# Optimization experiments

Measured on AMD Instinct MI355X. Metric: run time of the kernel, lower is better.

The kernel has to match this reference:

```python
"""Hybrid parallel-head-group backbone (DEPTH layers) for a flow-matching generator over latent tokens.

Inputs:
  x     (BATCH, SEQ, D_MODEL)      noisy latent tokens, flattened grid: row = t // GRID_W, col = t % GRID_W
  c     (BATCH, D_MODEL)           per-sample conditioning (timestep embedding + pooled condition)
  ctx   (BATCH, CTX_LEN, D_MODEL)  context tokens, an un-noised prefix through the same layer weights
  c_ctx (D_MODEL,)                 learned constant conditioning vector for context tokens
  per-layer weights stacked on a leading DEPTH axis.
Output: latent stream (BATCH, SEQ, D_MODEL).

Each layer: adaLN-modulated pre-RMSNorm -> single combined input projection whose columns are split into
three head groups (bidirectional gated DeltaNet | global GQA with 2-D axial rotary | windowed GQA with sinks),
concatenated into one output projection (gated residual); then an adaLN-modulated squared-ReLU MLP.
Context tokens read only context tokens; latent tokens read context and latent tokens.
"""
import math
import jax, jax.numpy as jnp
from jax import lax
import numpy as np

D_MODEL = 1024
BATCH = 8
SEQ = 2048
DEPTH = 2

GRID_W = 64
CTX_LEN = 256
HEAD_DIM = 64
ROT_PER_AXIS = HEAD_DIM // 2
ROPE_THETA = 10000.0
GDN_HEADS = 8
GDN_DK = 64
GDN_DV = 64
GDN_CONV = 5
GDN_CHUNK = 64
GA_HEADS = 4
GA_KV = 2
WA_HEADS = 4
WA_KV = 2
WINDOW = 128
Q_BLOCK = 128
D_FF = 4 * D_MODEL
N_MOD = 6
RMS_EPS = 1e-6
A_QKV = GDN_HEADS * (2 * GDN_DK + GDN_DV)
A_Z = GDN_HEADS * GDN_DV
A_GATES = 2 * GDN_HEADS
B_QKV = (GA_HEADS + 2 * GA_KV) * HEAD_DIM
C_QKV = (WA_HEADS + 2 * WA_KV) * HEAD_DIM
D_IN = A_QKV + A_Z + 2 * A_GATES + B_QKV + C_QKV
D_MIX = GDN_HEADS * GDN_DV + GA_HEADS * HEAD_DIM + WA_HEADS * HEAD_DIM


def rms_norm(x, g):
    xf = x.astype(jnp.float32)
    y = xf * lax.rsqrt(jnp.mean(jnp.square(xf), axis=-1, keepdims=True) + RMS_EPS)
    return (y * g.astype(jnp.float32)).astype(x.dtype)


def modulate(x, g, shift, scale):
    return rms_norm(x, g) * (1 + scale) + shift


def ada_mod(cond, w_mod, b_mod):
    return jnp.split(jax.nn.silu(cond) @ w_mod + b_mod, N_MOD, axis=-1)


def split_cols(p):
    sizes = (A_QKV, A_Z, A_GATES, A_GATES, B_QKV, C_QKV)
    offsets = [int(o) for o in np.cumsum(sizes)[:-1]]
    return jnp.split(p, offsets, axis=-1)


def l2_normalize(x):
    return x * lax.rsqrt(jnp.sum(jnp.square(x), axis=-1, keepdims=True) + 1e-6)


def short_conv(x, w):
    pad = GDN_CONV // 2
    t = x.shape[1]
    xp = jnp.pad(x, ((0, 0), (pad, pad), (0, 0)))
    return sum(xp[:, j:j + t] * w[j] for j in range(GDN_CONV))


def axial_rope_tables(rows, dtype):
    row = jnp.repeat(jnp.arange(rows, dtype=jnp.float32), GRID_W)
    col = jnp.tile(jnp.arange(GRID_W, dtype=jnp.float32), rows)
    half = ROT_PER_AXIS // 2
    inv_freq = ROPE_THETA ** (-jnp.arange(half, dtype=jnp.float32) / half)
    ang_r = row[:, None] * inv_freq
    ang_c = col[:, None] * inv_freq
    return tuple(a[:, None, :].astype(dtype) for a in
                 (jnp.cos(ang_r), jnp.sin(ang_r), jnp.cos(ang_c), jnp.sin(ang_c)))


def _rotate(x, cos, sin):
    x1, x2 = jnp.split(x, 2, axis=-1)
    return jnp.concatenate([x1 * cos - x2 * sin, x2 * cos + x1 * sin], axis=-1)


def apply_axial_rope(x, rope):
    cos_r, sin_r, cos_c, sin_c = rope
    return jnp.concatenate([_rotate(x[..., :ROT_PER_AXIS], cos_r, sin_r),
                            _rotate(x[..., ROT_PER_AXIS:], cos_c, sin_c)], axis=-1)


def gated_delta_chunked(q, k, v, g, beta, s0):
    """One direction of the gated delta rule S_t = a_t (I - b_t k_t k_t^T) S_{t-1} + b_t k_t v_t^T, o_t = S_t^T q_t,
    evaluated in chunks (WY form). q,k (B,T,H,DK) f32; v (B,T,H,DV); g (log decay), beta (B,T,H); s0 (B,H,DK,DV).
    q may be None: only the final state is returned."""
    b, t, h, dk = k.shape
    dv = v.shape[-1]
    n = t // GDN_CHUNK

    def chunks(a):
        a = a.reshape((b, n, GDN_CHUNK, h) + a.shape[3:])
        return jnp.moveaxis(a, (1, 3), (0, 2))

    kc, vc, gc, bc = chunks(k), chunks(v), chunks(g), chunks(beta)
    gcum = jnp.cumsum(gc, axis=-1)
    idx = jnp.arange(GDN_CHUNK)
    incl = idx[:, None] >= idx[None, :]
    decay = jnp.exp(jnp.where(incl, gcum[..., :, None] - gcum[..., None, :], -jnp.inf))
    kb = kc * bc[..., None]
    low = jnp.where(idx[:, None] > idx[None, :], jnp.einsum("nbhid,nbhjd->nbhij", kb, kc) * decay, 0.0)
    eye = jnp.eye(GDN_CHUNK, dtype=low.dtype)
    rhs = jnp.concatenate([vc * bc[..., None], kb * jnp.exp(gcum)[..., None]], axis=-1)
    sol = lax.linalg.triangular_solve(eye + low, rhs, left_side=True, lower=True, unit_diagonal=True)
    u, w = sol[..., :dv], sol[..., dv:]
    g_last = gcum[..., -1]
    k_end = kc * jnp.exp(g_last[..., None] - gcum)[..., None]

    def update(s, u_i, w_i, ke_i, gl_i):
        v_new = u_i - jnp.einsum("bhck,bhkv->bhcv", w_i, s)
        s_new = s * jnp.exp(gl_i)[..., None, None] + jnp.einsum("bhck,bhcv->bhkv", ke_i, v_new)
        return s_new, v_new

    if q is None:
        def step_state(s, xs):
            s_new, _ = update(s, *xs)
            return s_new, None
        s_fin, _ = lax.scan(step_state, s0, (u, w, k_end, g_last))
        return None, s_fin

    qc = chunks(q)
    intra = jnp.einsum("nbhid,nbhjd->nbhij", qc, kc) * decay
    q_dec = qc * jnp.exp(gcum)[..., None]

    def step(s, xs):
        u_i, w_i, ke_i, gl_i, q_i, a_i = xs
        s_new, v_new = update(s, u_i, w_i, ke_i, gl_i)
        o_i = jnp.einsum("bhck,bhkv->bhcv", q_i, s) + jnp.einsum("bhij,bhjv->bhiv", a_i, v_new)
        return s_new, o_i

    s_fin, o = lax.scan(step, s0, (u, w, k_end, g_last, q_dec, intra))
    return jnp.moveaxis(o, (0, 2), (1, 3)).reshape(b, t, h, dv), s_fin


def gdn_heads(qkv, beta_raw, alpha_raw, conv_w, a_log, dt_bias, with_q):
    b, t, _ = qkv.shape
    f32 = jnp.float32
    qkv = jax.nn.silu(short_conv(qkv, conv_w)).astype(f32)
    q, k, v = jnp.split(qkv, [GDN_HEADS * GDN_DK, 2 * GDN_HEADS * GDN_DK], axis=-1)
    k = l2_normalize(k.reshape(b, t, GDN_HEADS, GDN_DK))
    v = v.reshape(b, t, GDN_HEADS, GDN_DV)
    q = l2_normalize(q.reshape(b, t, GDN_HEADS, GDN_DK)) * GDN_DK ** -0.5 if with_q else None
    beta = jax.nn.sigmoid(beta_raw.astype(f32)).reshape(b, t, 2, GDN_HEADS)
    g = -jnp.exp(a_log.astype(f32)) * jax.nn.softplus(
        alpha_raw.astype(f32).reshape(b, t, 2, GDN_HEADS) + dt_bias.astype(f32))
    return q, k, v, g, beta


def direction_inputs(heads, d):
    q, k, v, g, beta = heads
    f = lambda a: None if a is None else (jnp.flip(a, axis=1) if d == 1 else a)
    return f(q), f(k), f(v), f(g[:, :, d]), f(beta[:, :, d])


def gated_out_norm(o, z, gain):
    b, t, h, dv = o.shape
    y = rms_norm(o, gain) * jax.nn.silu(z.reshape(b, t, h, dv).astype(jnp.float32))
    return y.reshape(b, t, h * dv).astype(z.dtype)


def gdn_mixer(a_qkv, a_z, a_beta, a_alpha, ca_qkv, ca_z, ca_beta, ca_alpha,
              conv_w, a_log, dt_bias, norm_g, need_ctx_out):
    lat = gdn_heads(a_qkv, a_beta, a_alpha, conv_w, a_log, dt_bias, True)
    ctxh = gdn_heads(ca_qkv, ca_beta, ca_alpha, conv_w, a_log, dt_bias, need_ctx_out)
    s0 = jnp.zeros((a_qkv.shape[0], GDN_HEADS, GDN_DK, GDN_DV), jnp.float32)
    o_lat, o_ctx = None, None
    for d in range(2):
        oc, sc = gated_delta_chunked(*direction_inputs(ctxh, d), s0)
        ol, _ = gated_delta_chunked(*direction_inputs(lat, d), sc)
        ol = jnp.flip(ol, axis=1) if d == 1 else ol
        o_lat = ol if o_lat is None else o_lat + ol
        if need_ctx_out:
            oc = jnp.flip(oc, axis=1) if d == 1 else oc
            o_ctx = oc if o_ctx is None else o_ctx + oc
    out = gated_out_norm(o_lat, a_z, norm_g)
    out_c = gated_out_norm(o_ctx, ca_z, norm_g) if need_ctx_out else None
    return out, out_c


def attn_heads(p, n_q, n_kv, qg, kg, rope, with_q):
    b, t, _ = p.shape
    q, k, v = jnp.split(p, [n_q * HEAD_DIM, (n_q + n_kv) * HEAD_DIM], axis=-1)
    k = rms_norm(k.reshape(b, t, n_kv, HEAD_DIM), kg)
    v = v.reshape(b, t, n_kv, HEAD_DIM)
    q = rms_norm(q.reshape(b, t, n_q, HEAD_DIM), qg) if with_q else None
    if rope is not None:
        k = apply_axial_rope(k, rope)
        q = apply_axial_rope(q, rope)
    return q, k, v


def global_gqa(q, k, v, qc, kc, vc):
    """Latent queries: one softmax over all latent keys + all context keys, swept in Q_BLOCK query blocks.
    Context queries (if given): softmax over context keys only."""
    b, t, hq, dh = q.shape
    hkv = k.shape[2]
    grp = hq // hkv
    scale = dh ** -0.5
    k_all = jnp.concatenate([k, kc], axis=1)
    v_all = jnp.concatenate([v, vc], axis=1)

    def block(qi):
        s = jnp.einsum("bqhgd,bkhd->bhgqk", qi, k_all).astype(jnp.float32) * scale
        p = jax.nn.softmax(s, axis=-1).astype(v_all.dtype)
        return jnp.einsum("bhgqk,bkhd->bqhgd", p, v_all)

    nb = t // Q_BLOCK
    qb = jnp.moveaxis(q.reshape(b, nb, Q_BLOCK, hkv, grp, dh), 1, 0)
    o = jnp.moveaxis(lax.map(block, qb), 0, 1).reshape(b, t, hq * dh)
    o_ctx = None
    if qc is not None:
        lc = qc.shape[1]
        s = jnp.einsum("bqhgd,bkhd->bhgqk", qc.reshape(b, lc, hkv, grp, dh), kc).astype(jnp.float32) * scale
        p = jax.nn.softmax(s, axis=-1).astype(vc.dtype)
        o_ctx = jnp.einsum("bhgqk,bkhd->bqhgd", p, vc).reshape(b, lc, hq * dh)
    return o, o_ctx


def window_gqa(q, k, v, qc, kc, vc, sink):
    """Latent queries: one softmax over latent keys with |i-j| <= WINDOW (banded blocks), all context keys,
    and a learned per-head sink logit. Context queries (if given): context keys + sink."""
    b, t, hq, dh = q.shape
    hkv = k.shape[2]
    grp = hq // hkv
    scale = dh ** -0.5
    f32 = jnp.float32
    nb = t // Q_BLOCK
    wb = WINDOW // Q_BLOCK
    nkb = 2 * wb + 1
    pad = ((0, 0), (wb * Q_BLOCK, wb * Q_BLOCK), (0, 0), (0, 0))

    def band(a):
        ap = jnp.pad(a, pad).reshape(b, nb + 2 * wb, Q_BLOCK, hkv, dh)
        return jnp.concatenate([ap[:, j:j + nb] for j in range(nkb)], axis=2)

    kw, vw = band(k), band(v)
    qi = jnp.arange(Q_BLOCK)
    kj = jnp.arange(nkb * Q_BLOCK) - wb * Q_BLOCK
    kpos = jnp.arange(nb)[:, None] * Q_BLOCK + kj[None, :]
    valid = (jnp.abs(kj[None, :] - qi[:, None]) <= WINDOW)[None] & ((kpos >= 0) & (kpos < t))[:, None, :]
    qb = q.reshape(b, nb, Q_BLOCK, hkv, grp, dh)
    s_win = jnp.einsum("bnqhgd,bnkhd->bnhgqk", qb, kw).astype(f32) * scale
    s_win = jnp.where(valid[None, :, None, None], s_win, -jnp.inf)
    s_ctx = jnp.einsum("bnqhgd,bchd->bnhgqc", qb, kc).astype(f32) * scale
    sink_col = jnp.broadcast_to(sink.astype(f32).reshape(hkv, grp, 1), s_win.shape[:-1])[..., None]
    p = jax.nn.softmax(jnp.concatenate([s_win, s_ctx, sink_col], axis=-1), axis=-1).astype(v.dtype)
    kwn = kw.shape[2]
    lc = kc.shape[1]
    o = (jnp.einsum("bnhgqk,bnkhd->bnqhgd", p[..., :kwn], vw)
         + jnp.einsum("bnhgqc,bchd->bnqhgd", p[..., kwn:kwn + lc], vc)).reshape(b, t, hq * dh)
    o_ctx = None
    if qc is not None:
        s = jnp.einsum("bqhgd,bkhd->bhgqk", qc.reshape(b, lc, hkv, grp, dh), kc).astype(f32) * scale
        sc = jnp.broadcast_to(sink.astype(f32).reshape(hkv, grp, 1), s.shape[:-1])[..., None]
        pc = jax.nn.softmax(jnp.concatenate([s, sc], axis=-1), axis=-1).astype(vc.dtype)
        o_ctx = jnp.einsum("bhgqk,bkhd->bqhgd", pc[..., :lc], vc).reshape(b, lc, hq * dh)
    return o, o_ctx


def sq_relu_mlp(h, w1, w2):
    return jnp.square(jax.nn.relu(h @ w1)) @ w2


def hybrid_layer(x, cx, cond, cond_ctx, rope, w_mod, b_mod, g_attn, w_in, gdn_conv_w, gdn_a_log,
                 gdn_dt_bias, gdn_norm_g, ga_q_norm_g, ga_k_norm_g, wa_q_norm_g, wa_k_norm_g, wa_sink,
                 w_out, g_mlp, w_mlp_in, w_mlp_out, need_ctx_out):
    sh_a, sc_a, gt_a, sh_m, sc_m, gt_m = ada_mod(cond, w_mod, b_mod)
    csh_a, csc_a, cgt_a, csh_m, csc_m, cgt_m = ada_mod(cond_ctx, w_mod, b_mod)
    a_qkv, a_z, a_beta, a_alpha, b_qkv, c_qkv = split_cols(modulate(x, g_attn, sh_a, sc_a) @ w_in)
    ca_qkv, ca_z, ca_beta, ca_alpha, cb_qkv, cc_qkv = split_cols(modulate(cx, g_attn, csh_a, csc_a) @ w_in)
    o_a, oc_a = gdn_mixer(a_qkv, a_z, a_beta, a_alpha, ca_qkv, ca_z, ca_beta, ca_alpha,
                          gdn_conv_w, gdn_a_log, gdn_dt_bias, gdn_norm_g, need_ctx_out)
    q, k, v = attn_heads(b_qkv, GA_HEADS, GA_KV, ga_q_norm_g, ga_k_norm_g, rope, True)
    qc, kc, vc = attn_heads(cb_qkv, GA_HEADS, GA_KV, ga_q_norm_g, ga_k_norm_g, None, need_ctx_out)
    o_b, oc_b = global_gqa(q, k, v, qc, kc, vc)
    q, k, v = attn_heads(c_qkv, WA_HEADS, WA_KV, wa_q_norm_g, wa_k_norm_g, rope, True)
    qc, kc, vc = attn_heads(cc_qkv, WA_HEADS, WA_KV, wa_q_norm_g, wa_k_norm_g, None, need_ctx_out)
    o_c, oc_c = window_gqa(q, k, v, qc, kc, vc, wa_sink)
    x = x + gt_a * (jnp.concatenate([o_a, o_b, o_c], axis=-1) @ w_out)
    x = x + gt_m * sq_relu_mlp(modulate(x, g_mlp, sh_m, sc_m), w_mlp_in, w_mlp_out)
    if need_ctx_out:
        cx = cx + cgt_a * (jnp.concatenate([oc_a, oc_b, oc_c], axis=-1) @ w_out)
        cx = cx + cgt_m * sq_relu_mlp(modulate(cx, g_mlp, csh_m, csc_m), w_mlp_in, w_mlp_out)
    return x, cx


def setup_inputs(seed: int = 0) -> dict:
    key = jax.random.key(seed)
    ks = jax.random.split(key, 24)
    f32 = jnp.float32
    L = DEPTH

    def nrm(k, shape, scale):
        return jax.random.normal(k, shape, f32) * scale

    def gain(k, shape):
        return 1.0 + 0.02 * jax.random.normal(k, shape, f32)

    dt = jnp.exp(jax.random.uniform(ks[10], (L, 2, GDN_HEADS), f32, math.log(1e-3), math.log(1e-1)))
    return {
        "x": nrm(ks[0], (BATCH, SEQ, D_MODEL), 1.0),
        "c": nrm(ks[1], (BATCH, D_MODEL), 1.0),
        "ctx": nrm(ks[2], (BATCH, CTX_LEN, D_MODEL), 1.0),
        "c_ctx": nrm(ks[3], (D_MODEL,), 1.0),
        "w_mod": nrm(ks[4], (L, D_MODEL, N_MOD * D_MODEL), 0.5 * D_MODEL ** -0.5),
        "b_mod": nrm(ks[5], (L, N_MOD * D_MODEL), 0.01),
        "g_attn": gain(ks[6], (L, D_MODEL)),
        "w_in": nrm(ks[7], (L, D_MODEL, D_IN), D_MODEL ** -0.5),
        "gdn_conv_w": nrm(ks[8], (L, GDN_CONV, A_QKV), GDN_CONV ** -0.5),
        "gdn_a_log": jnp.log(jax.random.uniform(ks[9], (L, 2, GDN_HEADS), f32, 1.0, 16.0)),
        "gdn_dt_bias": dt + jnp.log(-jnp.expm1(-dt)),
        "gdn_norm_g": gain(ks[11], (L, GDN_DV)),
        "ga_q_norm_g": gain(ks[12], (L, HEAD_DIM)),
        "ga_k_norm_g": gain(ks[13], (L, HEAD_DIM)),
        "wa_q_norm_g": gain(ks[14], (L, HEAD_DIM)),
        "wa_k_norm_g": gain(ks[15], (L, HEAD_DIM)),
        "wa_sink": nrm(ks[16], (L, WA_HEADS), 1.0),
        "w_out": nrm(ks[17], (L, D_MIX, D_MODEL), D_MIX ** -0.5),
        "g_mlp": gain(ks[18], (L, D_MODEL)),
        "w_mlp_in": nrm(ks[19], (L, D_MODEL, D_FF), D_MODEL ** -0.5),
        "w_mlp_out": nrm(ks[20], (L, D_FF, D_MODEL), D_FF ** -0.5),
    }


def reference(x, c, ctx, c_ctx, w_mod, b_mod, g_attn, w_in, gdn_conv_w, gdn_a_log, gdn_dt_bias,
              gdn_norm_g, ga_q_norm_g, ga_k_norm_g, wa_q_norm_g, wa_k_norm_g, wa_sink, w_out, g_mlp,
              w_mlp_in, w_mlp_out):
    t = x.shape[1]
    rows = t // GRID_W
    rope = axial_rope_tables(rows, x.dtype)
    cond = c[:, None, :]
    cond_ctx = c_ctx[None, None, :]
    cx = ctx
    for l in range(DEPTH):
        x, cx = hybrid_layer(x, cx, cond, cond_ctx, rope, w_mod[l], b_mod[l], g_attn[l], w_in[l],
                             gdn_conv_w[l], gdn_a_log[l], gdn_dt_bias[l], gdn_norm_g[l],
                             ga_q_norm_g[l], ga_k_norm_g[l], wa_q_norm_g[l], wa_k_norm_g[l], wa_sink[l],
                             w_out[l], g_mlp[l], w_mlp_in[l], w_mlp_out[l], l < DEPTH - 1)
    return x
```

## Files before the change

### kernel.hip

```cpp
#include <hip/hip_runtime.h>
#include <cstdio>
#include <cstdint>

#define GAS __attribute__((address_space(1)))
#define LAS __attribute__((address_space(3)))
typedef unsigned short bf16;
typedef short bf16x8 __attribute__((ext_vector_type(8)));
typedef float f32x4 __attribute__((ext_vector_type(4)));
typedef float f32x16 __attribute__((ext_vector_type(16)));
typedef unsigned v4u __attribute__((ext_vector_type(4)));
typedef GAS unsigned gu32;
#define RLX_AGENT __ATOMIC_RELAXED, __HIP_MEMORY_SCOPE_AGENT
#define LDS_WAIT() asm volatile("s_waitcnt lgkmcnt(0)" ::: "memory")

#ifndef MK_ONE_LAUNCH
#define MK_ONE_LAUNCH 1
#endif
#ifndef DUP
#define DUP -1
#endif
#ifndef MIXER_IN_MAIN
#define MIXER_IN_MAIN 1
#endif
constexpr int NWAVES = 8, NTHREADS = NWAVES * 64;

constexpr int DM = 1024, NB = 8, SEQ = 2048, CTXL = 256, TPB = SEQ + CTXL, NT = NB * TPB;
constexpr int NL = 2, DIN = 3104, NP = 3072, DFF = 4096, NMODC = 6 * DM;
constexpr int GH = 8;
constexpr float RMS_EPS = 1e-6f;
constexpr float C2 = 0.125f * 1.4426950408889634f;
constexpr float LOG2E = 1.4426950408889634f;
constexpr int PC_Z = 1536, PC_B = 2048, PC_C = 2560;
constexpr int NPHASES = 1 + 9 * NL;

constexpr size_t MiB = 1u << 20;
constexpr size_t WS_CTL = 0, CTL_ZERO_BYTES = 1 * MiB;
constexpr size_t WS_MOD = 1 * MiB;
constexpr size_t WS_ROPE = WS_MOD + 512 * 1024;
constexpr size_t WS_WIN = 2 * MiB;
constexpr int NPG = NP + 256;
constexpr size_t WS_WOUT = WS_WIN + (size_t)NPG * DM * 2;
constexpr size_t WS_W1 = WS_WOUT + (size_t)DM * DM * 2;
constexpr size_t WS_W2 = WS_W1 + (size_t)DFF * DM * 2;
constexpr size_t WS_XSC = 27 * MiB;
constexpr size_t WS_ACT = 35 * MiB;
constexpr size_t WS_G = 71 * MiB;
constexpr size_t WS_P = 74 * MiB;
constexpr size_t WS_OG = 182 * MiB;
constexpr size_t WS_H = 74 * MiB;
constexpr size_t WS_SLAB = 218 * MiB;
constexpr size_t WS_END = 254 * MiB;
static_assert(WS_H + (size_t)NT * DFF * 2 <= WS_SLAB && WS_SLAB + (size_t)128 * 65536 * 4 <= WS_END, "slabs");
static_assert(WS_W2 + (size_t)DM * DFF * 2 <= WS_XSC, "weights");
static_assert(WS_H + (size_t)NT * DFF * 2 <= WS_END && WS_OG + (size_t)2 * NT * 512 * 4 <= WS_END, "ws map");
constexpr int CW_BAR = 4096;

constexpr int LDS_BYTES = 147456;
constexpr int MISC_OFF = LDS_BYTES - 512;
static_assert(134912 <= MISC_OFF, "GDN LDS map");

__device__ __forceinline__ unsigned f2bf(float f) { unsigned u = __builtin_bit_cast(unsigned, f); return (u + 0x7fffu + ((u >> 16) & 1u)) >> 16; }
__device__ __forceinline__ unsigned pk2(float lo, float hi) { return f2bf(lo) | (f2bf(hi) << 16); }
__device__ __forceinline__ float bf2f(bf16 v) { return __builtin_bit_cast(float, (unsigned)v << 16); }
__device__ __forceinline__ float bfs2f(short v) { return __builtin_bit_cast(float, ((unsigned)(unsigned short)v) << 16); }
__device__ __forceinline__ float lane_xor(float v, int o, int lane) { return __builtin_bit_cast(float, __builtin_amdgcn_ds_bpermute((lane ^ o) << 2, __builtin_bit_cast(int, v))); }
__device__ __forceinline__ float wave_sum_l(float v, int lane) {
#pragma unroll
    for (int o = 1; o < 64; o <<= 1) v += lane_xor(v, o, lane);
    return v;
}
__device__ __forceinline__ float wave_max_l(float v, int lane) {
#pragma unroll
    for (int o = 1; o < 64; o <<= 1) v = fmaxf(v, lane_xor(v, o, lane));
    return v;
}
#define wave_sum(v) wave_sum_l((v), c.lane)
#define wave_max(v) wave_max_l((v), c.lane)
__device__ __forceinline__ float siluf(float v) { return v / (1.f + __expf(-v)); }

#define XB_TMO      128
#define XB_XCNT(j)  (256  + 64 * (j))
#define XB_XSUB(j)  (1280 + 64 * (j))
#define XB_XGEN(j)  (2304 + 64 * (j))
#define XB_TOP      3328
#define XB_TOPGEN   3392
#define XCD_BAR_WORDS 3456
#define XB_SPIN_CAP (1u << 22)
__device__ __forceinline__ unsigned xb_ld(unsigned* p)              { return __hip_atomic_load(p, __ATOMIC_RELAXED, __HIP_MEMORY_SCOPE_AGENT); }
__device__ __forceinline__ unsigned xb_add(unsigned* p, unsigned v) { return __hip_atomic_fetch_add(p, v, __ATOMIC_RELAXED, __HIP_MEMORY_SCOPE_AGENT); }
__device__ __forceinline__ unsigned xb_xcc_id() { return (unsigned)__builtin_amdgcn_s_getreg((3 << 11) | 20) & 0xFu; }
#define XB_SPIN(cond, bar) do { unsigned _sp = 0; while (cond) { __builtin_amdgcn_s_sleep(1); \
    if ((++_sp & 255u) == 0u) { if (xb_ld(&(bar)[XB_TMO])) break; if (_sp > XB_SPIN_CAP) { atomicAdd(&(bar)[XB_TMO], 1u); break; } } } } while (0)
struct XcdBarrier { unsigned* bar; unsigned x; volatile LAS unsigned* st; };
__device__ __forceinline__ XcdBarrier xcd_barrier_post(unsigned* bar, volatile LAS unsigned* st, bool leader) {
    XcdBarrier b; b.bar = bar; b.x = xb_xcc_id(); b.st = st;
    if (leader) (void)xb_add(&bar[XB_XCNT(b.x)], 1u);
    return b;
}
__device__ __forceinline__ void xcd_barrier_complete(unsigned* bar, unsigned x, unsigned& nloc, unsigned& nx) {
    const unsigned G = gridDim.x * gridDim.y * gridDim.z;
    unsigned sum, cnt, mine, sp = 0u;
    for (;;) {
        sum = 0u; cnt = 0u; mine = 0u;
#pragma unroll 1
        for (unsigned j = 0; j < 16; ++j) { const unsigned c = xb_ld(&bar[XB_XCNT(j)]); sum += c; cnt += (c > 0u) ? 1u : 0u; mine = (j == x) ? c : mine; }
        if (sum == G) break;
        __builtin_amdgcn_s_sleep(1);
        if ((++sp & 255u) == 0u) { if (xb_ld(&bar[XB_TMO])) break; if (sp > XB_SPIN_CAP) { atomicAdd(&bar[XB_TMO], 1u); break; } }
    }
    nloc = mine > 0u ? mine : 1u; nx = cnt > 0u ? cnt : 1u;
}
__device__ __forceinline__ void xcd_barrier(const XcdBarrier& b, bool leader) {
    asm volatile("s_waitcnt vmcnt(0)" ::: "memory");
    __syncthreads();
    if (leader) {
        unsigned* bar = b.bar; asm volatile("" : "+s"(bar));
        __builtin_amdgcn_s_waitcnt(0);
        unsigned nloc = b.st[0], nx = b.st[1];
        if (nloc == 0u) { xcd_barrier_complete(bar, b.x, nloc, nx); b.st[0] = nloc; b.st[1] = nx; }
        const unsigned old = xb_add(&bar[XB_XSUB(b.x)], 1u);
        const unsigned gen = old / nloc;
        if (old + 1u == (gen + 1u) * nloc) {
            __builtin_amdgcn_fence(__ATOMIC_RELEASE, "agent");
            asm volatile("s_waitcnt vmcnt(0)" ::: "memory");
            const unsigned og = xb_add(&bar[XB_TOP], 1u);
            const unsigned tg = og / nx;
            if (og + 1u == (tg + 1u) * nx) xb_add(&bar[XB_TOPGEN], 1u);
            else XB_SPIN(xb_ld(&bar[XB_TOPGEN]) == tg, bar);
            __builtin_amdgcn_fence(__ATOMIC_ACQUIRE, "agent");
            xb_add(&bar[XB_XGEN(b.x)], 1u);
            asm volatile("s_waitcnt vmcnt(0)" ::: "memory");
        } else {
            XB_SPIN(xb_ld(&bar[XB_XGEN(b.x)]) == gen, bar);
            __builtin_amdgcn_fence(__ATOMIC_ACQUIRE, "agent");
            asm volatile("s_waitcnt vmcnt(0)" ::: "memory");
        }
    }
    __syncthreads();
}

struct Args { const float* in[21]; float* out; unsigned char* ws; int ph_lo, ph_hi, li, pad; };
struct Ctx {
    LAS unsigned char* lds;
    int tid, lane, wave, G, bx, gw, NGW;
    const __attribute__((address_space(4))) Args* A;
};
#define c_in(i)  (c.A->in[i])
#define c_out    (c.A->out)
#define c_Win_t  ((bf16*)(c.A->ws + WS_WIN))
#define c_Wout_t ((bf16*)(c.A->ws + WS_WOUT))
#define c_W1_t   ((bf16*)(c.A->ws + WS_W1))
#define c_W2_t   ((bf16*)(c.A->ws + WS_W2))
#define c_ACT    ((bf16*)(c.A->ws + WS_ACT))
#define c_P      ((bf16*)(c.A->ws + WS_P))
#define c_H      ((bf16*)(c.A->ws + WS_H))
#define c_XSC    ((float*)(c.A->ws + WS_XSC))
#define c_Gt     ((float*)(c.A->ws + WS_G))
#define c_OG     ((float*)(c.A->ws + WS_OG))
#define c_MOD    ((float*)(c.A->ws + WS_MOD))
#define c_ROPE   ((float*)(c.A->ws + WS_ROPE))
__device__ __forceinline__ float* xs_row(const Ctx& c, int R) {
    const int b = R / TPB, tp = R - b * TPB;
    return tp < CTXL ? c_XSC + ((size_t)(b * CTXL + tp) << 10) : c_out + ((size_t)(b * SEQ + tp - CTXL) << 10);
}
__device__ __forceinline__ const float* in_row(const Ctx& c, int R) {
    const int b = R / TPB, tp = R - b * TPB;
    return tp < CTXL ? c_in(2) + ((size_t)(b * CTXL + tp) << 10) : c_in(0) + ((size_t)(b * SEQ + tp - CTXL) << 10);
}
__device__ __forceinline__ int mod_row(int R) { const int b = R / TPB, tp = R - b * TPB; return tp < CTXL ? 8 : b; }

__device__ __forceinline__ void transpose_item(const float* W, int K, int N, bf16* WT, int k0, int n0, int n0d, LAS float* scr, int lane) {
#pragma unroll 8
    for (int i = 0; i < 32; ++i) { const int kk = 2 * i + (lane >> 5); scr[kk * 33 + (lane & 31)] = W[(size_t)(k0 + kk) * N + n0 + (lane & 31)]; }
    LDS_WAIT(); asm volatile("" ::: "memory");
    const int cch = lane & 7;
#pragma unroll
    for (int j = 0; j < 4; ++j) { const int n = (lane >> 3) + 8 * j; const LAS float* s = scr + (8 * cch) * 33 + n;
        v4u o; o.x = pk2(s[0 * 33], s[1 * 33]); o.y = pk2(s[2 * 33], s[3 * 33]); o.z = pk2(s[4 * 33], s[5 * 33]); o.w = pk2(s[6 * 33], s[7 * 33]);
        *(GAS v4u*)(WT + (size_t)(n0d + n) * K + k0 + 8 * cch) = o; }
    LDS_WAIT(); asm volatile("" ::: "memory");
}
__device__ __forceinline__ void conv_weights(Ctx& c, int l) {
    LAS float* scr = (LAS float*)(c.lds + c.wave * 16384);
    constexpr int I_IN = 16 * 97, I_O = 16 * 32, I_1 = 16 * 128, I_2 = 64 * 32, NITEMS = I_IN + I_O + I_1 + I_2;
    const float* w_in = c_in(7) + (size_t)l * DM * DIN; const float* w_out = c_in(17) + (size_t)l * DM * DM;
    const float* w1 = c_in(19) + (size_t)l * DM * DFF; const float* w2 = c_in(20) + (size_t)l * DFF * DM;
    { unsigned zu_ = 0u; asm volatile("" : "+v"(zu_));
      for (int i = c.gw * 64 + c.lane; i < (NPG - DIN) * DM / 8; i += c.NGW * 64) ((v4u*)(c_Win_t + (size_t)DIN * DM))[i] = (v4u){zu_, zu_, zu_, zu_}; }
    for (int it = c.gw; it < NITEMS; it += c.NGW) {
        int r = it;
        if (r < I_IN) { const int kb = r / 97, nb = r % 97; const int nbd = nb < 64 ? nb : (nb == 64 ? 96 : nb - 1);
            transpose_item(w_in, DM, DIN, c_Win_t, 64 * kb, 32 * nb, 32 * nbd, scr, c.lane); continue; } r -= I_IN;
        if (r < I_O) { const int kb = r / 32, nb = r % 32; transpose_item(w_out, DM, DM, c_Wout_t, 64 * kb, 32 * nb, 32 * nb, scr, c.lane); continue; } r -= I_O;
        if (r < I_1) { const int kb = r / 128, nb = r % 128; transpose_item(w1, DM, DFF, c_W1_t, 64 * kb, 32 * nb, 32 * nb, scr, c.lane); continue; } r -= I_1;
        { const int kb = r / 32, nb = r % 32; transpose_item(w2, DFF, DM, c_W2_t, 64 * kb, 32 * nb, 32 * nb, scr, c.lane); }
    }
}
__device__ __forceinline__ void ada_mod_phase(Ctx& c) {
    LAS float* scond = (LAS float*)c.lds; LAS float* red = scond + 9 * 1024;
    if (c.bx < 192) {
        for (int i = c.tid; i < 9 * 1024; i += NTHREADS) { const int r = i >> 10, k = i & 1023; const float v = r < 8 ? c_in(1)[r * 1024 + k] : c_in(3)[k]; scond[i] = siluf(v); }
        __syncthreads();
        for (int u = c.bx; u < 192; u += c.G) {
            const int l = u / 96, cg = u % 96, col = cg * 64 + c.lane;
            const float* w = c_in(4) + (size_t)l * DM * NMODC + col;
            float acc[9];
#pragma unroll
            for (int r = 0; r < 9; ++r) acc[r] = 0.f;
            const int k0 = c.wave * 128;
#pragma unroll 4
            for (int k = k0; k < k0 + 128; ++k) { const float wv = w[(size_t)k * NMODC];
#pragma unroll
                for (int r = 0; r < 9; ++r) acc[r] += scond[r * 1024 + k] * wv; }
#pragma unroll
            for (int r = 0; r < 9; ++r) red[(c.wave * 9 + r) * 64 + c.lane] = acc[r];
            __syncthreads();
            for (int i = c.tid; i < 576; i += NTHREADS) { const int r = i >> 6, ln = i & 63; float s = 0.f;
#pragma unroll
                for (int w8 = 0; w8 < 8; ++w8) s += red[(w8 * 9 + r) * 64 + ln];
                const int cc = cg * 64 + ln; c_MOD[(size_t)(l * 9 + r) * NMODC + cc] = s + c_in(5)[l * NMODC + cc]; }
            __syncthreads();
        }
    }
    const int gid = c.bx * NTHREADS + c.tid;
    if (gid < 96 * 16) { const int pos = gid >> 4, i = gid & 15; const float inv = powf(10000.f, -(float)i / 16.f);
        const float p = (float)(pos < 32 ? pos : pos - 32); const float a = p * inv; c_ROPE[2 * gid] = cosf(a); c_ROPE[2 * gid + 1] = sinf(a); }
}

__device__ __forceinline__ void norm_phase(Ctx& c, int l, int which  ) {
    const float* g = (which == 0 ? c_in(6) : c_in(18)) + l * DM;
    const bool skip_ctx = (which == 1 && l == NL - 1);
    for (int R = c.gw; R < NT; R += c.NGW) {
        const int b = R / TPB, tp = R - b * TPB;
        if (skip_ctx && tp < CTXL) continue;
        const bool first = (l == 0 && which == 0);
        const float* src = first ? in_row(c, R) : xs_row(c, R);
        const f32x4* xr = (const f32x4*)src + c.lane;
        f32x4 v[4]; float ss = 0.f;
#pragma unroll
        for (int j = 0; j < 4; ++j) v[j] = xr[64 * j];
        if (which == 0 && l > 0 && tp < CTXL) {
            const float* gm = c_MOD + (size_t)((l - 1) * 9 + 8) * NMODC + 5 * DM; const float* slab = (const float*)(c.A->ws + WS_SLAB);
#pragma unroll
            for (int j = 0; j < 4; ++j) { const float* sp = slab + ((size_t)((b * 4 + j) * 4) << 16) + tp * 256 + 4 * c.lane; f32x4 a = *(const f32x4*)sp;
#pragma unroll
                for (int ks = 1; ks < 4; ++ks) a += *(const f32x4*)(sp + ((size_t)ks << 16));
                v[j] = v[j] + *(const f32x4*)(gm + 4 * c.lane + 256 * j) * a; ((f32x4*)xs_row(c, R) + c.lane)[64 * j] = v[j]; } }
#pragma unroll
        for (int j = 0; j < 4; ++j) ss += (v[j].x * v[j].x + v[j].y * v[j].y) + (v[j].z * v[j].z + v[j].w * v[j].w);
        if (first) { f32x4* xo = (f32x4*)xs_row(c, R) + c.lane;
#pragma unroll
            for (int j = 0; j < 4; ++j) xo[64 * j] = v[j]; }
        const float rstd = rsqrtf(wave_sum(ss) * (1.f / DM) + RMS_EPS);
        const int rb = tp < CTXL ? 8 : b;
        const float* mrow = c_MOD + (size_t)(l * 9 + rb) * NMODC + (which == 0 ? 0 : 3 * DM);
        unsigned long long* o8 = (unsigned long long*)(c_ACT + (size_t)R * DM) + c.lane;
#pragma unroll
        for (int j = 0; j < 4; ++j) { const int col = 4 * c.lane + 256 * j;
            const f32x4 gg = *(const f32x4*)(g + col), sh = *(const f32x4*)(mrow + col), sc = *(const f32x4*)(mrow + DM + col);
            const float y0 = v[j].x * rstd * gg.x * (1.f + sc.x) + sh.x, y1 = v[j].y * rstd * gg.y * (1.f + sc.y) + sh.y;
            const float y2 = v[j].z * rstd * gg.z * (1.f + sc.z) + sh.z, y3 = v[j].w * rstd * gg.w * (1.f + sc.w) + sh.w;
            o8[64 * j] = (unsigned long long)pk2(y0, y1) | ((unsigned long long)pk2(y2, y3) << 32); }
    }
}

template <class Epi>
__device__ __forceinline__ void gemm_naive(const Ctx& c, const bf16* A, const bf16* Bt, int M, int N, int K, const Epi& E, bool skip_ctx) {
    const int nN = N / 32, nM = M / 64, r = c.lane & 31, h = c.lane >> 5;
    for (int u = c.gw; u < nM * nN; u += c.NGW) {
        const int mt = u / nN, nt = u - mt * nN, row0 = mt * 64, col0 = nt * 32;
        if (skip_ctx && (row0 % TPB) < CTXL) continue;
        const bf16* a0 = A + (size_t)(row0 + r) * K + 8 * h; const bf16* a1 = a0 + (size_t)32 * K; const bf16* b0 = Bt + (size_t)(col0 + r) * K + 8 * h;
        f32x16 c0, c1;
#pragma unroll
        for (int i = 0; i < 16; ++i) { c0[i] = 0.f; c1[i] = 0.f; }
#pragma unroll 4
        for (int k = 0; k < K; k += 16) {
            const bf16x8 fa0 = *(const bf16x8*)(a0 + k), fa1 = *(const bf16x8*)(a1 + k), fb = *(const bf16x8*)(b0 + k);
            c0 = __builtin_amdgcn_mfma_f32_32x32x16_bf16(fa0, fb, c0, 0, 0, 0);
            c1 = __builtin_amdgcn_mfma_f32_32x32x16_bf16(fa1, fb, c1, 0, 0, 0);
        }
        E(c0, row0, col0 + r, h); E(c1, row0 + 32, col0 + r, h);
    }
}
struct EpiInProj { bf16* P; float* G;
    __device__ __forceinline__ void operator()(const f32x16& a, int row0, int col, int h) const {
#pragma unroll
        for (int i = 0; i < 16; ++i) { const int row = row0 + (i & 3) + 8 * (i >> 2) + 4 * h;
            if (col < NP) P[(size_t)row * NP + col] = (bf16)f2bf(a[i]); else G[(size_t)row * 32 + (col - NP)] = a[i]; } } };
struct EpiGates { float* G;
    __device__ __forceinline__ void operator()(const f32x16& a, int row0, int col, int h) const {
#pragma unroll
        for (int i = 0; i < 16; ++i) { const int row = row0 + (i & 3) + 8 * (i >> 2) + 4 * h; G[(size_t)row * 32 + col] = a[i]; } } };
struct EpiResid { const Ctx* c; const float* gate;
    __device__ __forceinline__ void operator()(const f32x16& a, int row0, int col, int h) const {
#pragma unroll
        for (int i = 0; i < 16; ++i) { const int row = row0 + (i & 3) + 8 * (i >> 2) + 4 * h;
            float* xr = xs_row(*c, row); const float gt = gate[(size_t)mod_row(row) * NMODC + col]; xr[col] += gt * a[i]; } } };
struct EpiRelu2 { bf16* H;
    __device__ __forceinline__ void operator()(const f32x16& a, int row0, int col, int h) const {
#pragma unroll
        for (int i = 0; i < 16; ++i) { const int row = row0 + (i & 3) + 8 * (i >> 2) + 4 * h; const float v = fmaxf(a[i], 0.f); H[(size_t)row * DFF + col] = (bf16)f2bf(v * v); } } };

namespace pg8 {
#define PG8_LAS __attribute__((address_space(3)))
typedef unsigned short bf16_t;
typedef short bf16x8 __attribute__((ext_vector_type(8)));
typedef float f32x4 __attribute__((ext_vector_type(4)));
typedef unsigned u32x4 __attribute__((ext_vector_type(4)));
constexpr int BM = 256, BK = 64, HALF = 128, HTB = HALF * BK * 2  , STAGE_BYTES = 8 * HTB, NXCD = 8, WGM = 8;

__host__ __device__ __forceinline__ int lds_byte(int r, int c) { const int st = (r >> 4) * 2 + (c >> 5), rr = r & 15, cc = c & 31, ob = rr * 64 + cc * 2; return st * 1024 + (ob ^ (((ob >> 9) & 1) << 5)); }
__host__ __device__ __forceinline__ void stage_rc(int b, int& R, int& C) { const int st = b / 1024, sb = b % 1024, swz = sb ^ (((sb >> 9) & 1) << 5); R = (st >> 1) * 16 + swz / 64; C = (st & 1) * 32 + (swz % 64) / 2; }
__host__ __device__ __forceinline__ int perm32(int rho) { const int n = rho >> 4, i = rho & 15; return 8 * (i >> 2) + 4 * n + (i & 3); }

struct Unit { int pm, pn, koff; };
struct Gemm { const bf16_t* A; const bf16_t* Bt; int M, N, K, ld; };

struct StaticOrder {
    int nM, nN, nwg, G, c;
    __host__ __device__ void init(int M, int N, int G_, int c_) { nM = M / BM; nN = N / BM; nwg = nM * nN; G = G_; c = c_; }
    __host__ __device__ bool next(int i, Unit& u) const {
        const long L = (long)i * G + c; if (L >= nwg) return false;
        int wgid = (int)L; { const int q = nwg / NXCD, r = nwg % NXCD, xcd = wgid % NXCD, off = wgid / NXCD; wgid = (xcd < r ? xcd * (q + 1) : r * (q + 1) + (xcd - r) * q) + off; }
        const int nig = WGM * nN, gid = wgid / nig, fm = gid * WGM, gsz = (nM - fm) < WGM ? (nM - fm) : WGM;
        u.pm = fm + ((wgid % nig) % gsz); u.pn = (wgid % nig) / gsz; u.koff = 0; return true;
    }
    __device__ __forceinline__ void a_ready(const Unit&) const {}
    __device__ __forceinline__ void done(const Unit&) const {}
};

__device__ __forceinline__ unsigned cvt_pk_bf16(float lo, float hi) { unsigned r; asm volatile("v_cvt_pk_bf16_f32 %0, %1, %2" : "=v"(r) : "v"(lo), "v"(hi)); return r; }
template <int ACT  > struct EpiBf16 {
    static constexpr bool PERM = true, AFTER_DRAIN = false; static_assert(ACT == 0 || ACT == 2, "EpiBf16: ACT is 0 (none) or 2 (squared relu)");
    bf16_t* O; int ldc; const float* bias; int split_cols; size_t split_stride; float scale0;
    __device__ __forceinline__ void operator()(const f32x4 (&acc)[2][2][4][2], const Unit& u, int wr, int wc, int fr, int fq) const {
        const int row0 = u.pm * BM + wr * 64 + fr; int colt = u.pn * BM; bf16_t* base = O;
        float sc = 1.f; if (split_cols) { const int t = colt / split_cols; base += (size_t)t * split_stride; colt -= t * split_cols; if (t == 0) sc = scale0; }
        const int col0 = colt + wc * 32 + 8 * fq, bcol0 = u.pn * BM + wc * 32 + 8 * fq;
        f32x4 bv[2][2]; float zf_ = 0.f; asm volatile("" : "+v"(zf_)); const f32x4 z4_ = (f32x4){zf_, zf_, zf_, zf_};
#pragma unroll
        for (int bj = 0; bj < 2; ++bj)
#pragma unroll
            for (int n = 0; n < 2; ++n) bv[bj][n] = bias ? *(const f32x4*)(bias + bcol0 + bj * HALF + 4 * n) : z4_;
#pragma unroll
        for (int ai = 0; ai < 2; ++ai)
#pragma unroll
            for (int m = 0; m < 4; ++m) { bf16_t* rowp = base + (size_t)(row0 + ai * HALF + m * 16) * ldc + col0;
#pragma unroll
                for (int bj = 0; bj < 2; ++bj) { f32x4 v0 = acc[ai][bj][m][0] + bv[bj][0], v1 = acc[ai][bj][m][1] + bv[bj][1];
                    if (ACT == 2) { v0 = __builtin_elementwise_max(v0, z4_); v1 = __builtin_elementwise_max(v1, z4_); v0 = v0 * v0; v1 = v1 * v1; }
                    v0 = v0 * sc; v1 = v1 * sc; u32x4 w; w.x = cvt_pk_bf16(v0[0], v0[1]); w.y = cvt_pk_bf16(v0[2], v0[3]); w.z = cvt_pk_bf16(v1[0], v1[1]); w.w = cvt_pk_bf16(v1[2], v1[3]);
                    *(u32x4*)(rowp + bj * HALF) = w; } }
    }
};

struct EpiInProjG {
    static constexpr bool PERM = true, AFTER_DRAIN = false;
    bf16_t* P; float* G;
    __device__ __forceinline__ void operator()(const f32x4 (&acc)[2][2][4][2], const Unit& u, int wr, int wc, int fr, int fq) const {
        const int row0 = u.pm * BM + wr * 64 + fr;
        if (u.pn < 12) {
            const int col0 = u.pn * BM + wc * 32 + 8 * fq;
#pragma unroll
            for (int ai = 0; ai < 2; ++ai)
#pragma unroll
                for (int m = 0; m < 4; ++m) { bf16_t* rowp = P + (size_t)(row0 + ai * HALF + m * 16) * 3072 + col0;
#pragma unroll
                    for (int bj = 0; bj < 2; ++bj) { const f32x4 v0 = acc[ai][bj][m][0], v1 = acc[ai][bj][m][1];
                        u32x4 w; w.x = cvt_pk_bf16(v0[0], v0[1]); w.y = cvt_pk_bf16(v0[2], v0[3]); w.z = cvt_pk_bf16(v1[0], v1[1]); w.w = cvt_pk_bf16(v1[2], v1[3]);
                        *(u32x4*)(rowp + bj * HALF) = w; } }
        } else if (wc == 0) {
#pragma unroll
            for (int ai = 0; ai < 2; ++ai)
#pragma unroll
                for (int m = 0; m < 4; ++m) { float* gp = G + (size_t)(row0 + ai * HALF + m * 16) * 32 + 8 * fq; *(f32x4*)gp = acc[ai][0][m][0]; *(f32x4*)(gp + 4) = acc[ai][0][m][1]; }
        }
    }
};
struct EpiGateRes {
    static constexpr bool PERM = false, AFTER_DRAIN = false;
    float* xsc; float* out; const float* gate;
    __device__ __forceinline__ void operator()(const f32x4 (&acc)[2][2][4][2], const Unit& u, int wr, int wc, int fr, int fq) const {
        const int b = u.pm / 9, seg = u.pm - 9 * b;
        float* base = seg == 0 ? xsc + ((size_t)(b * 256) << 10) : out + ((size_t)(b * 2048 + (seg - 1) * 256) << 10);
        const float* grow = gate + (size_t)(seg == 0 ? 8 : b) * 6144;
        const int col0 = u.pn * BM + wc * 32 + 4 * fq;
        f32x4 gv[2][2];
#pragma unroll
        for (int bj = 0; bj < 2; ++bj)
#pragma unroll
            for (int n = 0; n < 2; ++n) gv[bj][n] = *(const f32x4*)(grow + col0 + bj * HALF + n * 16);
#pragma unroll
        for (int ai = 0; ai < 2; ++ai)
#pragma unroll
            for (int m = 0; m < 4; ++m) { float* rowp = base + (size_t)(ai * HALF + wr * 64 + m * 16 + fr) * 1024 + col0;
#pragma unroll
                for (int bj = 0; bj < 2; ++bj)
#pragma unroll
                    for (int n = 0; n < 2; ++n) { f32x4* p = (f32x4*)(rowp + bj * HALF + n * 16); *p = *p + gv[bj][n] * acc[ai][bj][m][n]; }
                if (m & 1) asm volatile("" ::: "memory"); }
    }
};
struct CtxSplitOrder {
    int G, c, NS, kslice;
    __device__ void init(int G_, int c_, int NS_, int K) { G = G_; c = c_; NS = NS_; kslice = K / NS_; }
    __device__ bool next(int i, Unit& u) const { const int L = i * G + c; if (L >= 32 * NS) return false; const int t = L / NS, ks = L - t * NS; u.pm = 9 * (t >> 2); u.pn = t & 3; u.koff = ks * kslice; return true; }
    __device__ __forceinline__ void a_ready(const Unit&) const {}
    __device__ __forceinline__ void done(const Unit&) const {}
};
struct EpiSlab {
    static constexpr bool PERM = false, AFTER_DRAIN = false;
    float* slab; int NS, kslice;
    __device__ __forceinline__ void operator()(const f32x4 (&acc)[2][2][4][2], const Unit& u, int wr, int wc, int fr, int fq) const {
        float* base = slab + ((size_t)(((u.pm / 9) * 4 + u.pn) * NS + u.koff / kslice) << 16);
        const int col0 = wc * 32 + 4 * fq;
#pragma unroll
        for (int ai = 0; ai < 2; ++ai)
#pragma unroll
            for (int m = 0; m < 4; ++m) { float* rowp = base + (ai * HALF + wr * 64 + m * 16 + fr) * 256 + col0;
#pragma unroll
                for (int bj = 0; bj < 2; ++bj)
#pragma unroll
                    for (int n = 0; n < 2; ++n) *(f32x4*)(rowp + bj * HALF + n * 16) = acc[ai][bj][m][n]; }
    }
};
struct RowOrder {
    StaticOrder so; bool lat_only;
    __device__ void init(int N, int G_, int c_, bool lat) { lat_only = lat; so.init(lat ? 16384 : 18432, N, G_, c_); }
    __device__ bool next(int i, Unit& u) const { if (!so.next(i, u)) return false; if (lat_only) u.pm = 9 * (u.pm >> 3) + 1 + (u.pm & 7); return true; }
    __device__ __forceinline__ void a_ready(const Unit&) const {}
    __device__ __forceinline__ void done(const Unit&) const {}
};
template <class Epi, class Sched, bool ALIGN_EPI = false, bool SP2 = false>
__device__ __forceinline__ void gemm_phase(PG8_LAS unsigned char* lds, const Gemm g, const Sched& S, const Epi& E, const int tid) {
    const int wid = __builtin_amdgcn_readfirstlane(tid >> 6), lane = tid & 63, wr = wid >> 2, wc = wid & 3, fr = lane & 15, fq = lane >> 4;
    const int K = g.ld, nt = g.K / BK;
    float zf_ = 0.f; asm volatile("" : "+v"(zf_));
    unsigned voffA[2], voffB[2];
#pragma unroll
    for (int i = 0; i < 2; ++i) { int R, C; stage_rc(tid * 16 + i * 8192, R, C); const int Rb = Epi::PERM ? ((R & ~31) + perm32(R & 31)) : R;
        voffA[i] = (unsigned)(R * K + C) * 2u; voffB[i] = (unsigned)(Rb * K + C) * 2u; }
    const size_t kstep = (size_t)(BK * 2);
    const size_t hstep = (size_t)HALF * K * 2;
    const size_t tstep = 2 * hstep;
    const unsigned ldsw = (unsigned)wid * 1024u;
    const int aoff = lds_byte(wr * 64 + fr, fq * 8), boff = lds_byte(wc * 32 + fr, fq * 8);
#define PG8_SA(b, h) (((b) * 2 + (h)) * HTB)
#define PG8_SB(b, h) ((4 + (b) * 2 + (h)) * HTB)
#define PG8_STAGE(bufoff, gbase, voff) do { _Pragma("unroll") for (int _i = 0; _i < 2; ++_i) \
        __builtin_amdgcn_global_load_lds((const unsigned*)((const char*)(gbase) + (voff)[_i]), (PG8_LAS unsigned*)(lds + (bufoff) + ldsw + _i * 8192), 16, 0, 0); } while (0)
#define PG8_LDA(dst, b, h) do { _Pragma("unroll") for (int m = 0; m < 4; ++m) _Pragma("unroll") for (int k = 0; k < 2; ++k) dst[m][k] = *(const PG8_LAS bf16x8*)(lds + PG8_SA(b, h) + aoff + m * 2048 + k * 1024); } while (0)
#define PG8_LDB(dst, b, h) do { _Pragma("unroll") for (int n = 0; n < 2; ++n) _Pragma("unroll") for (int k = 0; k < 2; ++k) dst[n][k] = *(const PG8_LAS bf16x8*)(lds + PG8_SB(b, h) + boff + n * 2048 + k * 1024); } while (0)
#define PG8_MMA(ai, bj, At, Bt) do { __builtin_amdgcn_s_setprio(1); _Pragma("unroll") for (int m = 0; m < 4; ++m) _Pragma("unroll") for (int n = 0; n < 2; ++n) _Pragma("unroll") for (int k = 0; k < 2; ++k) \
        acc[ai][bj][m][n] = __builtin_amdgcn_mfma_f32_16x16x32_bf16(Bt[n][k], At[m][k], acc[ai][bj][m][n], 0, 0, 0); __builtin_amdgcn_s_setprio(0); } while (0)
#define PG8_WAIT_V(n) asm volatile("s_waitcnt vmcnt(" #n ")" ::: "memory")
#define PG8_WAIT_L(n) asm volatile("s_waitcnt lgkmcnt(" #n ")" ::: "memory")
#define PG8_BAR __builtin_amdgcn_s_barrier()
#define PG8_SCHED __builtin_amdgcn_sched_barrier(0)
    Unit cur, nxt; int ui = 0;
    if (!S.next(0, cur)) return;
    f32x4 acc[2][2][4][2];
#pragma unroll
    for (int a = 0; a < 2; ++a)
#pragma unroll
        for (int b = 0; b < 2; ++b)
#pragma unroll
            for (int m = 0; m < 4; ++m)
#pragma unroll
                for (int n = 0; n < 2; ++n) acc[a][b][m][n] = (f32x4){zf_, zf_, zf_, zf_};
    bf16x8 At[4][2], B0[2][2], B1[2][2];
    const char* cA = (const char*)g.A + (size_t)cur.pm * tstep + (size_t)cur.koff * 2; const char* cB = (const char*)g.Bt + (size_t)cur.pn * tstep + (size_t)cur.koff * 2;
    S.a_ready(cur);
    if constexpr (SP2) {
        PG8_STAGE(PG8_SB(0, 0), cB, voffB); PG8_STAGE(PG8_SB(0, 1), cB + hstep, voffB); PG8_STAGE(PG8_SA(0, 0), cA, voffA); PG8_STAGE(PG8_SA(0, 1), cA + hstep, voffA);
        if (wr == 1) PG8_BAR;
        PG8_WAIT_V(2); PG8_BAR;
        PG8_STAGE(PG8_SB(1, 0), cB + kstep, voffB); PG8_STAGE(PG8_SA(1, 0), cA + kstep, voffA); PG8_STAGE(PG8_SB(1, 1), cB + hstep + kstep, voffB);
        PG8_WAIT_V(6); PG8_BAR;
    } else {
        PG8_STAGE(PG8_SB(0, 0), cB, voffB); PG8_STAGE(PG8_SA(0, 0), cA, voffA); PG8_STAGE(PG8_SB(0, 1), cB + hstep, voffB); PG8_STAGE(PG8_SA(0, 1), cA + hstep, voffA);
        if (wr == 1) PG8_BAR;
        PG8_WAIT_V(4); PG8_BAR;
        PG8_STAGE(PG8_SB(1, 0), cB + kstep, voffB); PG8_STAGE(PG8_SA(1, 0), cA + kstep, voffA); PG8_STAGE(PG8_SB(1, 1), cB + hstep + kstep, voffB);
        PG8_WAIT_V(6); PG8_BAR;
    }
    for (;;) {
        const bool has_next = S.next(ui + 1, nxt);
        const char* nA = has_next ? (const char*)g.A + (size_t)nxt.pm * tstep + (size_t)nxt.koff * 2 : cA; const char* nB = has_next ? (const char*)g.Bt + (size_t)nxt.pn * tstep + (size_t)nxt.koff * 2 : cB;
        for (int t = 0; t < nt; t += 2) {
            const bool last = (t == nt - 2);
            const char* a1 = cA + (size_t)(t + 1) * kstep;
            const char* a2 = last ? nA : cA + (size_t)(t + 2) * kstep; const char* b2 = last ? nB : cB + (size_t)(t + 2) * kstep;
            const char* a3 = a2 + kstep; const char* b3 = b2 + kstep;
            if (last && has_next) S.a_ready(nxt);
            if constexpr (SP2) {
            PG8_LDB(B0, 0, 0); PG8_LDB(B1, 0, 1); PG8_SCHED; PG8_LDA(At, 0, 0); PG8_STAGE(PG8_SA(1, 1), a1 + hstep, voffA);
            PG8_WAIT_V(8); PG8_WAIT_L(0); PG8_BAR; PG8_MMA(0, 0, At, B0); PG8_MMA(0, 1, At, B1); PG8_BAR; PG8_SCHED;
            PG8_LDA(At, 0, 1); PG8_STAGE(PG8_SB(0, 0), b2, voffB); PG8_STAGE(PG8_SB(0, 1), b2 + hstep, voffB); PG8_STAGE(PG8_SA(0, 0), a2, voffA);
            PG8_WAIT_V(8); PG8_WAIT_L(0); PG8_BAR; PG8_MMA(1, 0, At, B0); PG8_MMA(1, 1, At, B1); PG8_BAR; PG8_SCHED;
            PG8_LDB(B0, 1, 0); PG8_LDB(B1, 1, 1); PG8_SCHED; PG8_LDA(At, 1, 0); PG8_STAGE(PG8_SA(0, 1), a2 + hstep, voffA);
            PG8_WAIT_V(8); PG8_WAIT_L(0); PG8_BAR; PG8_MMA(0, 0, At, B0); PG8_MMA(0, 1, At, B1); PG8_BAR; PG8_SCHED;
            PG8_LDA(At, 1, 1); PG8_STAGE(PG8_SB(1, 0), b3, voffB); PG8_STAGE(PG8_SB(1, 1), b3 + hstep, voffB); PG8_STAGE(PG8_SA(1, 0), a3, voffA);
            PG8_WAIT_V(8); PG8_WAIT_L(0); PG8_BAR; PG8_MMA(1, 0, At, B0); PG8_MMA(1, 1, At, B1); PG8_BAR; PG8_SCHED;
            } else {
            PG8_LDB(B0, 0, 0); PG8_SCHED; PG8_LDA(At, 0, 0); PG8_STAGE(PG8_SA(1, 1), a1 + hstep, voffA);
            PG8_WAIT_L(8); PG8_BAR; PG8_WAIT_L(0); PG8_MMA(0, 0, At, B0); PG8_BAR; PG8_SCHED;
            PG8_LDB(B1, 0, 1); PG8_STAGE(PG8_SB(0, 0), b2, voffB);
            PG8_BAR; PG8_WAIT_L(0); PG8_MMA(0, 1, At, B1); PG8_BAR;
            PG8_LDA(At, 0, 1); PG8_STAGE(PG8_SA(0, 0), a2, voffA);
            PG8_BAR; PG8_WAIT_L(0); PG8_MMA(1, 0, At, B0); PG8_BAR; PG8_SCHED;
            PG8_STAGE(PG8_SB(0, 1), b2 + hstep, voffB);
            PG8_WAIT_V(6); PG8_BAR; PG8_MMA(1, 1, At, B1); PG8_BAR;
            PG8_LDB(B0, 1, 0); PG8_SCHED; PG8_LDA(At, 1, 0); PG8_STAGE(PG8_SA(0, 1), a2 + hstep, voffA);
            PG8_WAIT_L(8); PG8_BAR; PG8_WAIT_L(0); PG8_MMA(0, 0, At, B0); PG8_BAR; PG8_SCHED;
            PG8_LDB(B1, 1, 1); PG8_STAGE(PG8_SB(1, 0), b3, voffB);
            PG8_BAR; PG8_WAIT_L(0); PG8_MMA(0, 1, At, B1); PG8_BAR;
            PG8_LDA(At, 1, 1); PG8_STAGE(PG8_SA(1, 0), a3, voffA);
            PG8_BAR; PG8_WAIT_L(0); PG8_MMA(1, 0, At, B0); PG8_BAR; PG8_SCHED;
            PG8_STAGE(PG8_SB(1, 1), b3 + hstep, voffB);
            PG8_WAIT_V(6); PG8_BAR; PG8_MMA(1, 1, At, B1); PG8_BAR;
            }
        }
        if constexpr (ALIGN_EPI) { if (wr == 0) PG8_BAR; }
        if constexpr (!Epi::AFTER_DRAIN) { E(acc, cur, wr, wc, fr, fq); S.done(cur); }
        if (!has_next) break;
#pragma unroll
        for (int a = 0; a < 2; ++a)
#pragma unroll
            for (int b = 0; b < 2; ++b)
#pragma unroll
                for (int m = 0; m < 4; ++m)
#pragma unroll
                    for (int n = 0; n < 2; ++n) acc[a][b][m][n] = (f32x4){zf_, zf_, zf_, zf_};
        cur = nxt; cA = nA; cB = nB; ++ui;
        if constexpr (ALIGN_EPI) { if (wr == 1) PG8_BAR; }
    }
    PG8_WAIT_V(0);
    if constexpr (!ALIGN_EPI) { if (wr == 0) PG8_BAR; }
    PG8_BAR;
    if constexpr (Epi::AFTER_DRAIN) { E.fused(acc, cur, wr, wc, fr, fq, lds, wid, lane); S.done(cur); }
#undef PG8_SA
#undef PG8_SB
#undef PG8_STAGE
#undef PG8_LDA
#undef PG8_LDB
#undef PG8_MMA
#undef PG8_WAIT_V
#undef PG8_WAIT_L
#undef PG8_BAR
#undef PG8_SCHED
}
}

__device__ __forceinline__ void attn_prep_phase(Ctx& c, int l, const bool dry = false) {
    const float* gq_b = c_in(12) + l * 64; const float* gk_b = c_in(13) + l * 64; const float* gq_c = c_in(14) + l * 64; const float* gk_c = c_in(15) + l * 64;
    const float* rope = c_ROPE; bf16* P = c_P; const int lane = c.lane;
    for (int it = c.gw; it < NT / 2; it += c.NGW) {
        bf16x8 raw[3];
#pragma unroll
        for (int k = 0; k < 3; ++k) { const int ch = lane + 64 * k, row = ch >= 96, cr = ch - 96 * row, rng = cr >= 48, cc = cr - 48 * rng;
            raw[k] = *(const bf16x8*)(P + (size_t)(2 * it + row) * NP + (rng ? PC_C : PC_B) + cc * 8); }
#pragma unroll
        for (int k = 0; k < 3; ++k) { const int ch = lane + 64 * k, row = ch >= 96, cr = ch - 96 * row, rng = cr >= 48, cc = cr - 48 * rng, jj = cc >> 3, p = cc & 7;
            const int R = 2 * it + row; const int tp = R % TPB; const bool isq = jj < 4;
            const float* gn = (rng ? (isq ? gq_c : gk_c) : (isq ? gq_b : gk_b)) + 8 * p;
            float x[8], ss = 0.f;
#pragma unroll
            for (int e = 0; e < 8; ++e) { x[e] = bfs2f(raw[k][e]); ss += x[e] * x[e]; }
            ss += lane_xor(ss, 1, lane); ss += lane_xor(ss, 2, lane); ss += lane_xor(ss, 4, lane);
            const float rstd = rsqrtf(ss * (1.f / 64.f) + RMS_EPS);
            const f32x4 g0 = *(const f32x4*)gn, g1 = *(const f32x4*)(gn + 4);
            float y[8];
#pragma unroll
            for (int e = 0; e < 8; ++e) y[e] = x[e] * rstd * (e < 4 ? g0[e] : g1[e - 4]);
            if (tp >= CTXL) { const int t = tp - CTXL; const int pos = p < 4 ? (t >> 6) : 32 + (t & 63);
                const float* rt = rope + 2 * (pos * 16 + 8 * (p & 1));
                const f32x4 r0 = *(const f32x4*)rt, r1 = *(const f32x4*)(rt + 4), r2 = *(const f32x4*)(rt + 8), r3 = *(const f32x4*)(rt + 12);
                const float cs[8] = {r0[0], r0[2], r1[0], r1[2], r2[0], r2[2], r3[0], r3[2]}, sn[8] = {r0[1], r0[3], r1[1], r1[3], r2[1], r2[3], r3[1], r3[3]};
#pragma unroll
                for (int e = 0; e < 8; ++e) { const float partner = lane_xor(y[e], 2, lane); y[e] = (p & 2) ? (y[e] * cs[e] + partner * sn[e]) : (y[e] * cs[e] - partner * sn[e]); } }
            const float sc = isq ? C2 : 1.f;
            v4u o; o.x = pk2(y[0] * sc, y[1] * sc); o.y = pk2(y[2] * sc, y[3] * sc); o.z = pk2(y[4] * sc, y[5] * sc); o.w = pk2(y[6] * sc, y[7] * sc);
            if (dry) o = __builtin_bit_cast(v4u, raw[k]);
            *(v4u*)(P + (size_t)R * NP + (rng ? PC_C : PC_B) + cc * 8) = o; }
    }
}

__device__ __forceinline__ void gdn_naive_unit(Ctx& c, int l, int u, LAS float* kq  ) {
    const int d = u & 1, h = (u >> 1) & 7, b = u >> 4, lane = c.lane;
    const float* cw = c_in(8) + (size_t)l * 5 * 1536;
    LAS float* wts = kq + 128;
#pragma unroll
    for (int j = 0; j < 5; ++j) { wts[(3 * j) * 64 + lane] = cw[j * 1536 + h * 64 + lane]; wts[(3 * j + 1) * 64 + lane] = cw[j * 1536 + 512 + h * 64 + lane]; wts[(3 * j + 2) * 64 + lane] = cw[j * 1536 + 1024 + h * 64 + lane]; }
    LDS_WAIT(); asm volatile("" ::: "memory");
    const float Aexp = __expf(c_in(9)[l * 16 + d * 8 + h]), dtb = c_in(10)[l * 16 + d * 8 + h];
    float S[64];
#pragma unroll
    for (int i = 0; i < 64; ++i) S[i] = 0.f;
    float* og = c_OG + (size_t)d * NT * 512;
    for (int seg = 0; seg < 2; ++seg) {
        const int len = seg ? SEQ : CTXL, base = b * TPB + (seg ? CTXL : 0);
        for (int i = 0; i < len; ++i) {
            const int t = d ? len - 1 - i : i; const int R = base + t;
            float qc = 0.f, kc = 0.f, vc = 0.f;
#pragma unroll
            for (int j = 0; j < 5; ++j) { const int tt = t + j - 2;
                if (tt >= 0 && tt < len) { const bf16* pr = c_P + (size_t)(base + tt) * NP + h * 64 + lane;
                    qc += wts[(3 * j) * 64 + lane] * bf2f(pr[0]); kc += wts[(3 * j + 1) * 64 + lane] * bf2f(pr[512]); vc += wts[(3 * j + 2) * 64 + lane] * bf2f(pr[1024]); } }
            qc = siluf(qc); kc = siluf(kc); vc = siluf(vc);
            const float q = qc * rsqrtf(wave_sum(qc * qc) + 1e-6f) * 0.125f, k = kc * rsqrtf(wave_sum(kc * kc) + 1e-6f);
            const float braw = c_Gt[(size_t)R * 32 + d * 8 + h], araw = c_Gt[(size_t)R * 32 + 16 + d * 8 + h] + dtb;
            const float beta = 1.f / (1.f + __expf(-braw));
            const float sp = araw > 20.f ? araw : log1pf(__expf(araw));
            const float a = __expf(-Aexp * sp);
            kq[lane] = k; kq[64 + lane] = q;
            LDS_WAIT(); asm volatile("" ::: "memory");
            float kS = 0.f;
#pragma unroll
            for (int i2 = 0; i2 < 64; ++i2) { S[i2] *= a; kS += kq[i2] * S[i2]; }
            const float vn = beta * (vc - kS);
            float o = 0.f;
#pragma unroll
            for (int i2 = 0; i2 < 64; ++i2) { S[i2] += kq[i2] * vn; o += kq[64 + i2] * S[i2]; }
            og[(size_t)R * 512 + h * 64 + lane] = o;
            LDS_WAIT(); asm volatile("" ::: "memory");
        }
    }
}

__device__ __forceinline__ void attn_naive_unit(Ctx& c, int l, int u, LAS float* sc  ) {
    const int typ = u & 1, hq = (u >> 1) & 3, R = u >> 3; const int lane = c.lane;
    const int b = R / TPB, tp = R - b * TPB; const bool isctx = tp < CTXL;
    if (isctx && l == NL - 1) return;
    const int pc = typ ? PC_C : PC_B, hkv = hq >> 1;
    const int tq = tp - CTXL;
    LAS float* qs = sc + 2304;
    qs[lane] = bf2f(c_P[(size_t)R * NP + pc + hq * 64 + lane]);
    LDS_WAIT(); asm volatile("" ::: "memory");
    float qv[64];
#pragma unroll
    for (int i = 0; i < 64; ++i) qv[i] = qs[i];
    int lo = CTXL, hi = CTXL;
    if (!isctx) { if (typ == 0) { lo = CTXL; hi = TPB; } else { lo = CTXL + (tq - 128 > 0 ? tq - 128 : 0); hi = CTXL + (tq + 128 < SEQ - 1 ? tq + 128 : SEQ - 1) + 1; } }
    const int nkA = CTXL, nkB = hi - lo, nk = nkA + nkB;
    const bf16* Kb = c_P + (size_t)b * TPB * NP + pc + 256 + hkv * 64;
    const bf16* Vb = Kb + 128;
    float mx = -INFINITY;
    for (int j0 = 0; j0 < nk; j0 += 64) {
        const int j = j0 + lane; float s = -INFINITY;
        if (j < nk) { const int kr = j < nkA ? j : lo + (j - nkA); const bf16x8* kp = (const bf16x8*)(Kb + (size_t)kr * NP); s = 0.f;
#pragma unroll
            for (int q8 = 0; q8 < 8; ++q8) { const bf16x8 kk = kp[q8];
#pragma unroll
                for (int e = 0; e < 8; ++e) s += qv[q8 * 8 + e] * bfs2f(kk[e]); } }
        sc[j] = s; mx = fmaxf(mx, s);
    }
    mx = wave_max(mx);
    float sinkl = 0.f;
    if (typ) { sinkl = c_in(16)[l * 4 + hq] * LOG2E; mx = fmaxf(mx, sinkl); }
    LDS_WAIT(); asm volatile("" ::: "memory");
    float lsum = 0.f;
    for (int j0 = 0; j0 < nk; j0 += 64) { const int j = j0 + lane; float p = 0.f; if (j < nk) p = exp2f(sc[j] - mx); sc[j] = p; lsum += p; }
    lsum = wave_sum(lsum);
    if (typ) lsum += exp2f(sinkl - mx);
    LDS_WAIT(); asm volatile("" ::: "memory");
    float o = 0.f;
    for (int j = 0; j < nkA; ++j) o += sc[j] * bf2f(Vb[(size_t)j * NP + lane]);
    for (int j = 0; j < nkB; ++j) o += sc[nkA + j] * bf2f(Vb[(size_t)(lo + j) * NP + lane]);
    c_ACT[(size_t)R * DM + 512 + typ * 256 + hq * 64 + lane] = (bf16)f2bf(o / lsum);
    LDS_WAIT(); asm volatile("" ::: "memory");
}
__device__ __forceinline__ void mixer_naive_phase(Ctx& c, int l) {
    LAS float* wl = (LAS float*)c.lds + c.wave * 2432;
    const bool gdn_wave = (c.wave == 0 && c.bx < 128);
    if (gdn_wave) { gdn_naive_unit(c, l, c.bx, wl); return; }
    const int aw = c.bx * NWAVES + c.wave - (c.bx < 128 ? c.bx + 1 : 128);
    const int NAW = c.G * NWAVES - (c.G < 128 ? c.G : 128);
    for (int u = aw; u < NT * 8; u += NAW) attn_naive_unit(c, l, u, wl);
}

#ifndef ATTN_STORE16
#define ATTN_STORE16(p,v) (*(u32x4*)(p)=(v))
#endif
namespace attn_body {
using bf16=unsigned short;
using bf16x8=__attribute__((ext_vector_type(8)))short;
using s16x4=__attribute__((ext_vector_type(4)))short;
using f32x16=__attribute__((ext_vector_type(16)))float;
using u32x4=__attribute__((ext_vector_type(4)))unsigned;
constexpr int D=64,QP=3072,OP=1024;
constexpr int NW=8,QBLK=32,QB=QBLK*NW,KVBLK=64;
__device__ __forceinline__ int crow(int r,int hi){return (r&3)+8*(r>>2)+4*hi;}
#define SBAR() __builtin_amdgcn_sched_barrier(0)
__device__ __forceinline__ void wmask(f32x16&p0,f32x16&p1,int rel,int hi){
  const float NEG=-INFINITY; const int kb=rel+4*hi;
  #pragma unroll
  for(int r=0;r<16;++r){const int kv=kb+(r&3)+8*(r>>2); if(kv>128||kv<-128)p0[r]=NEG; if(kv+32>128||kv+32<-128)p1[r]=NEG;}
}

constexpr int NSLOT=3, SLOTB=8192;
constexpr int LDS_K=0, LDS_V=NSLOT*SLOTB, LDS_WS=2*NSLOT*SLOTB, LDS_OST=LDS_WS+NW*64*4, LDS_BYTES=LDS_OST+NW*4096;
constexpr float C2=0.125f*1.4426950408889634f;
__device__ __forceinline__ void glds16(const void*gsrc,unsigned lds_dst){unsigned keep;
  asm volatile("s_mov_b32 %0, m0\n\ts_mov_b32 m0, %2\n\ts_nop 0\n\tglobal_load_lds_dwordx4 %1, off\n\ts_mov_b32 m0, %0":"=&s"(keep):"v"(gsrc),"s"(lds_dst):"memory");}
__device__ __forceinline__ float max3f(float a,float b,float c){float r;asm("v_max3_f32 %0, %1, %2, %3":"=v"(r):"v"(a),"v"(b),"v"(c));return r;}
__device__ __forceinline__ float max2f(float a,float b){float r;asm("v_max_f32_e32 %0, %1, %2":"=v"(r):"v"(a),"v"(b));return r;}
__device__ __forceinline__ float fadd_s(float a,float b){float r;asm("v_add_f32_e32 %0, %1, %2":"=v"(r):"v"(a),"v"(b));return r;}
__device__ __forceinline__ float fsub_s(float a,float b){float r;asm("v_sub_f32_e32 %0, %1, %2":"=v"(r):"v"(a),"v"(b));return r;}
typedef float f32x2_t __attribute__((ext_vector_type(2))); typedef __bf16 bf16x2_t __attribute__((ext_vector_type(2)));
__device__ __forceinline__ unsigned cvtpk_s(float lo,float hi){f32x2_t v={lo,hi};bf16x2_t b=__builtin_convertvector(v,bf16x2_t);return __builtin_bit_cast(unsigned,b);}
#define WAIT_BAR(N) asm volatile("s_waitcnt vmcnt(" #N ") lgkmcnt(0)\n\ts_barrier":::"memory")

__device__ __forceinline__ void qkt(f32x16&p0,f32x16&p1,const char*Kslot,const bf16x8*qr,const f32x16&negm,int r32,int hi){
  const char*kb=Kslot+hi*1024+r32*16;
  #pragma unroll
  for(int d0=0;d0<4;++d0){
    const bf16x8 b0=*reinterpret_cast<const bf16x8*>(kb+d0*2048);
    const bf16x8 b1=*reinterpret_cast<const bf16x8*>(kb+d0*2048+512);
    if(d0==0){p0=__builtin_amdgcn_mfma_f32_32x32x16_bf16(b0,qr[0],negm,0,0,0);p1=__builtin_amdgcn_mfma_f32_32x32x16_bf16(b1,qr[0],negm,0,0,0);}
    else{p0=__builtin_amdgcn_mfma_f32_32x32x16_bf16(b0,qr[d0],p0,0,0,0);p1=__builtin_amdgcn_mfma_f32_32x32x16_bf16(b1,qr[d0],p1,0,0,0);}}
}
typedef __attribute__((address_space(3))) const char* lds_cptr;
typedef short v4i16_t __attribute__((ext_vector_type(4)));
__device__ __forceinline__ void kload8(bf16x8*kf,lds_cptr kp){
  kf[0]=*(const __attribute__((address_space(3))) bf16x8*)(kp);      kf[1]=*(const __attribute__((address_space(3))) bf16x8*)(kp+512);
  kf[2]=*(const __attribute__((address_space(3))) bf16x8*)(kp+2048); kf[3]=*(const __attribute__((address_space(3))) bf16x8*)(kp+2560);
  kf[4]=*(const __attribute__((address_space(3))) bf16x8*)(kp+4096); kf[5]=*(const __attribute__((address_space(3))) bf16x8*)(kp+4608);
  kf[6]=*(const __attribute__((address_space(3))) bf16x8*)(kp+6144); kf[7]=*(const __attribute__((address_space(3))) bf16x8*)(kp+6656);
}
__device__ __forceinline__ void kload2(bf16x8*kf,lds_cptr kp,int j){ kf[2*j]=*(const __attribute__((address_space(3))) bf16x8*)(kp+j*2048); kf[2*j+1]=*(const __attribute__((address_space(3))) bf16x8*)(kp+j*2048+512); }
__device__ __forceinline__ s16x4 vtr(lds_cptr p){ return __builtin_bit_cast(s16x4,__builtin_amdgcn_ds_read_tr16_b64_v4i16((__attribute__((address_space(3))) v4i16_t*)p)); }
__device__ __forceinline__ float rowmax(const f32x16&p0,const f32x16&p1){
  float a=max3f(p0[0],p0[1],p1[0]),b=max3f(p0[2],p0[3],p1[1]);a=max3f(a,p1[2],p1[3]);
  #pragma unroll
  for(int r=4;r<16;r+=4){a=max3f(a,p0[r],p0[r+1]);b=max3f(b,p0[r+2],p0[r+3]);a=max3f(a,p1[r],p1[r+1]);b=max3f(b,p1[r+2],p1[r+3]);}
  const float m=max2f(a,b);
  auto rr=__builtin_amdgcn_permlane32_swap(__float_as_uint(m),__float_as_uint(m),false,false);
  return max2f(__uint_as_float(rr[0]),__uint_as_float(rr[1]));
}
__device__ __forceinline__ void pv(f32x16*o,int vb,bf16x8 pa0,bf16x8 pa1,bf16x8 pa2,bf16x8 pa3){
  #pragma unroll
  for(int d0=0;d0<2;++d0){s16x4 lo[4],hi[4];
    #pragma unroll
    for(int ks=0;ks<4;++ks){
      asm volatile("ds_read_b64_tr_b16 %0,%1 offset:%c2":"=&v"(lo[ks]):"v"(vb),"i"(d0*4096+ks*1024):"memory");
      asm volatile("ds_read_b64_tr_b16 %0,%1 offset:%c2":"=&v"(hi[ks]):"v"(vb),"i"(d0*4096+ks*1024+512):"memory");}
    asm volatile("s_waitcnt lgkmcnt(0)":::"memory");SBAR();
    #define PK(k) (bf16x8){lo[k][0],lo[k][1],lo[k][2],lo[k][3],hi[k][0],hi[k][1],hi[k][2],hi[k][3]}
    o[d0]=__builtin_amdgcn_mfma_f32_32x32x16_bf16(pa0,PK(0),o[d0],0,0,0);
    o[d0]=__builtin_amdgcn_mfma_f32_32x32x16_bf16(pa1,PK(1),o[d0],0,0,0);
    o[d0]=__builtin_amdgcn_mfma_f32_32x32x16_bf16(pa2,PK(2),o[d0],0,0,0);
    o[d0]=__builtin_amdgcn_mfma_f32_32x32x16_bf16(pa3,PK(3),o[d0],0,0,0);
    #undef PK
  }
}

#ifndef ATTN_STORE16
#define ATTN_STORE16(p,v) (*(u32x4*)(p)=(v))
#endif
template<int THRL> __device__ __forceinline__ void attn_unit(const bf16*Qrow0,const bf16*__restrict__ Kh,const bf16*__restrict__ Vh,bf16*Orow0,const int NT,const int woff,const int kq0,const float sinkl,const bool has_sink,const bool domask,char*shm,const int tid){
  const int lane=tid&63,r32=lane&31,hi=lane>>5; const int wid=__builtin_amdgcn_readfirstlane(tid>>6);
  const bf16*Qw=Qrow0+(long)(wid*QBLK)*QP;
  const unsigned lds0=(unsigned)(uintptr_t)shm;
  float*wsf=(float*)(shm+LDS_WS)+wid*64;
  const bf16*ksrc=Kh+(long)lane*QP+wid*8;
  const bf16*vsrc=Vh+(long)(16*(wid&3)+(lane>>2))*QP+(wid>>2)*32+(lane&3)*8;
  const unsigned kdst=lds0+LDS_K+wid*1024, vdst=lds0+LDS_V+wid*1024;
  #define KROW(t) (KVBLK*(t)+(((t)>=4)?woff:0))
  #define DMA_K(t,slot) glds16(ksrc+(long)KROW(t)*QP,(unsigned)__builtin_amdgcn_readfirstlane(kdst+(slot)))
  #define DMA_V(t,slot) glds16(vsrc+(long)KROW(t)*QP,(unsigned)__builtin_amdgcn_readfirstlane(vdst+(slot)))
  const int vb0=(int)(lds0+LDS_V)+((lane>>4)&1)*32+(lane&3)*8+(4*hi+((lane&15)>>2))*64;
  const char*Kbase=shm+LDS_K; bf16x8 kf[8];
  const lds_cptr shm3=(lds_cptr)shm; const lds_cptr kp0=shm3+LDS_K+hi*1024+r32*16; const lds_cptr vp0=shm3+LDS_V+((lane>>4)&1)*32+(lane&3)*8+(4*hi+((lane&15)>>2))*64;
  DMA_K(0,0);DMA_V(0,0);DMA_K(1,SLOTB);
  bf16x8 qr[4];
  #pragma unroll
  for(int d0=0;d0<4;++d0)qr[d0]=*reinterpret_cast<const bf16x8*>(&Qw[(long)r32*QP+d0*16+hi*8]);
  float mhat=0.f,l_reg=0.f;f32x16 o[2];o[0]=f32x16{};o[1]=f32x16{};f32x16 negm=f32x16{};asm volatile("":"+v"(negm));
  const int qrel=wid*QBLK+r32;
  #define CMASK(P0,P1,t) do{ if(domask&&(t)>=4) wmask(P0,P1,kq0+KVBLK*(t)-qrel,hi); }while(0)
  bool resc=false;
  #define START(P0,P1) do{ const float rm=rowmax(P0,P1); resc=false; \
    { const float dl=rm; mhat=fadd_s(mhat,dl); \
      _Pragma("unroll") for(int r=0;r<16;++r){P0[r]=fsub_s(P0[r],dl);P1[r]=fsub_s(P1[r],dl);} \
      _Pragma("unroll") for(int r=0;r<16;++r)negm[r]=-mhat; asm volatile("":"+v"(negm)); } \
    _Pragma("unroll") for(int r=0;r<16;++r)P0[r]=__builtin_amdgcn_exp2f(P0[r]); }while(0)
  #define RESC() do{ if(resc){ asm volatile("s_waitcnt lgkmcnt(0)":::"memory"); \
      _Pragma("unroll") for(int d_=0;d_<2;++d_) _Pragma("unroll") for(int r=0;r<16;++r)o[d_][r]*=wsf[crow(r,hi)]; } }while(0)
  f32x16 pA0,pA1,pB0,pB1;
  int sl_prev=0,sl_cur=0,sl_next=SLOTB;
  #define ROT() do{sl_prev=sl_cur;sl_cur=sl_next;sl_next=(sl_next==(NSLOT-1)*SLOTB)?0:sl_next+SLOTB;}while(0)
  DMA_K(2,2*SLOTB);
  WAIT_BAR(3);
  qkt(pA0,pA1,Kbase,qr,negm,r32,hi);asm volatile("s_nop 15\n\ts_nop 7":"+v"(pA0),"+v"(pA1));CMASK(pA0,pA1,0);
  START(pA0,pA1);
  _Pragma("unroll") for(int r=0;r<16;++r)pA1[r]=__builtin_amdgcn_exp2f(pA1[r]);
  WAIT_BAR(0);
  DMA_K(3,0);DMA_V(1,SLOTB);
  ROT();
  kload8(kf,kp0+sl_cur);
  WAIT_BAR(2);
  s16x4 vlo[8],vhi[8]; u32x4 pw0,pw1,pw2,pw3;
  #define PKW(P,B) cvtpk_s(P[B],P[B+1])
  #define PAF(k) __builtin_bit_cast(bf16x8,pw##k)
  #define VFR(i) (bf16x8){vlo[i][0],vlo[i][1],vlo[i][2],vlo[i][3],vhi[i][0],vhi[i][1],vhi[i][2],vhi[i][3]}
  #define PIN(x) asm volatile("":"+v"(x))
  #define MX3(a,b,c) __builtin_fmaxf(__builtin_fmaxf((a),(b)),(c))
  #define GAPA(MF,A0,A1,A2,A3,W0,W1,PW) do{ MF; sacc+=A0; sacc+=A1; sacc+=A2; sacc+=A3; PIN(sacc); W0; W1; PIN(PW); SBAR(); }while(0)
  #define EX(v) __builtin_amdgcn_exp2f(v)
  #define GAPB(MF,X,B) do{ MF; X[B]=EX(X[B]); X[B+1]=EX(X[B+1]); X[B+2]=EX(X[B+2]); X[B+3]=EX(X[B+3]); PIN(X); SBAR(); }while(0)
  #define VRD(i) do{ vlo[i]=vtr(vp_+(((i)>>2)*4096+((i)&3)*1024)); vhi[i]=vtr(vp_+(((i)>>2)*4096+((i)&3)*1024+512)); }while(0)
  #define KRD(G,j) do{ if(G){ kload2(kf,kp0+sl_next,j); SBAR(); } }while(0)
  #define STEP(C0,C1,P0,P1,t,GK,GV,GL) do{ SBAR(); \
    const lds_cptr vp_=vp0+sl_prev; \
    VRD(0); SBAR(); float sacc=(P0[0]+P0[1]); \
    GAPA(C0=__builtin_amdgcn_mfma_f32_32x32x16_bf16(kf[0],qr[0],negm,0,0,0), P0[2],P0[3],P0[4],P0[5],     pw0[0]=PKW(P0,0), pw0[1]=PKW(P0,2), pw0); \
    VRD(4); SBAR(); GAPA(C1=__builtin_amdgcn_mfma_f32_32x32x16_bf16(kf[1],qr[0],negm,0,0,0), P0[6],P0[7],P0[8],P0[9],     pw0[2]=PKW(P0,4), pw0[3]=PKW(P0,6), pw0); \
    VRD(1); SBAR(); GAPA(C0=__builtin_amdgcn_mfma_f32_32x32x16_bf16(kf[2],qr[1],C0,0,0,0),   P0[10],P0[11],P0[12],P0[13], pw1[0]=PKW(P0,8), pw1[1]=PKW(P0,10), pw1); \
    VRD(5); SBAR(); GAPA(C1=__builtin_amdgcn_mfma_f32_32x32x16_bf16(kf[3],qr[1],C1,0,0,0),   P0[14],P0[15],P1[0],P1[1],   pw1[2]=PKW(P0,12),pw1[3]=PKW(P0,14), pw1); \
    VRD(2); SBAR(); GAPA(C0=__builtin_amdgcn_mfma_f32_32x32x16_bf16(kf[4],qr[2],C0,0,0,0),   P1[2],P1[3],P1[4],P1[5],     pw2[0]=PKW(P1,0), pw2[1]=PKW(P1,2), pw2); \
    VRD(6); SBAR(); GAPA(C1=__builtin_amdgcn_mfma_f32_32x32x16_bf16(kf[5],qr[2],C1,0,0,0),   P1[6],P1[7],P1[8],P1[9],     pw2[2]=PKW(P1,4), pw2[3]=PKW(P1,6), pw2); \
    VRD(3); SBAR(); GAPA(C0=__builtin_amdgcn_mfma_f32_32x32x16_bf16(kf[6],qr[3],C0,0,0,0),   P1[10],P1[11],P1[12],P1[13], pw3[0]=PKW(P1,8), pw3[1]=PKW(P1,10), pw3); \
    VRD(7); SBAR(); GAPA(C1=__builtin_amdgcn_mfma_f32_32x32x16_bf16(kf[7],qr[3],C1,0,0,0),   P1[14],P1[15],0.f,0.f,       pw3[2]=PKW(P1,12),pw3[3]=PKW(P1,14), pw3); \
    l_reg+=sacc; \
    if(GK){DMA_K((t)+3,sl_cur);} if(GV){DMA_V((t)+1,sl_next);} \
    CMASK(C0,C1,t); \
    { float a=MX3(C0[0],C0[1],C1[0]),b=MX3(C0[2],C0[3],C1[1]); a=MX3(a,C1[2],C1[3]); \
      _Pragma("unroll") for(int r=4;r<16;r+=4){a=MX3(a,C0[r],C0[r+1]);b=MX3(b,C0[r+2],C0[r+3]);a=MX3(a,C1[r],C1[r+1]);b=MX3(b,C1[r+2],C1[r+3]);} \
      float rm=__builtin_fmaxf(a,b); { auto rr=__builtin_amdgcn_permlane32_swap(__float_as_uint(rm),__float_as_uint(rm),false,false); rm=__builtin_fmaxf(__uint_as_float(rr[0]),__uint_as_float(rr[1])); } \
      resc=false; \
      if(__builtin_expect(__any(rm>(float)THRL),0)){ const float dl=__builtin_fmaxf(rm,0.f); mhat+=dl; \
        _Pragma("unroll") for(int r=0;r<16;++r){C0[r]-=dl;C1[r]-=dl;} \
        _Pragma("unroll") for(int r=0;r<16;++r)negm[r]=-mhat; asm volatile("":"+v"(negm)); \
        const float f=__builtin_amdgcn_exp2f(-dl); l_reg*=f; if(hi==0)wsf[r32]=f; resc=true; } } \
    SBAR(); \
    GAPB(o[0]=__builtin_amdgcn_mfma_f32_32x32x16_bf16(PAF(0),VFR(0),o[0],0,0,0), C0,0); \
    GAPB(o[1]=__builtin_amdgcn_mfma_f32_32x32x16_bf16(PAF(0),VFR(4),o[1],0,0,0), C0,4); \
    KRD(GL,0); GAPB(o[0]=__builtin_amdgcn_mfma_f32_32x32x16_bf16(PAF(1),VFR(1),o[0],0,0,0), C0,8); \
    KRD(GL,1); GAPB(o[1]=__builtin_amdgcn_mfma_f32_32x32x16_bf16(PAF(1),VFR(5),o[1],0,0,0), C0,12); \
    KRD(GL,2); GAPB(o[0]=__builtin_amdgcn_mfma_f32_32x32x16_bf16(PAF(2),VFR(2),o[0],0,0,0), C1,0); \
    KRD(GL,3); GAPB(o[1]=__builtin_amdgcn_mfma_f32_32x32x16_bf16(PAF(2),VFR(6),o[1],0,0,0), C1,4); \
    GAPB(o[0]=__builtin_amdgcn_mfma_f32_32x32x16_bf16(PAF(3),VFR(3),o[0],0,0,0), C1,8); \
    GAPB(o[1]=__builtin_amdgcn_mfma_f32_32x32x16_bf16(PAF(3),VFR(7),o[1],0,0,0), C1,12); \
    }while(0)
  int t=1;
  for(;t+5<NT;t+=2){
    STEP(pB0,pB1,pA0,pA1,t,true,true,true);     WAIT_BAR(2); RESC(); ROT();
    STEP(pA0,pA1,pB0,pB1,t+1,true,true,true);   WAIT_BAR(2); RESC(); ROT();
  }
  #define ENDW(tt) do{ if((tt)+3<NT){WAIT_BAR(2);} else if((tt)+2<NT){WAIT_BAR(1);} else {WAIT_BAR(0);} }while(0)
  for(;t+1<NT;t+=2){
    STEP(pB0,pB1,pA0,pA1,t,(t+3<NT),(t+1<NT),(t+1<NT));       ENDW(t);   RESC(); ROT();
    STEP(pA0,pA1,pB0,pB1,t+1,(t+4<NT),(t+2<NT),(t+2<NT));     ENDW(t+1); RESC(); ROT();
  }
  STEP(pB0,pB1,pA0,pA1,NT-1,false,false,false); RESC();
  { float sacc=pB0[0]+pB0[1]; _Pragma("unroll") for(int r=2;r<16;++r)sacc+=pB0[r]; _Pragma("unroll") for(int r=0;r<16;++r)sacc+=pB1[r]; l_reg+=sacc;
    pw0=(u32x4){PKW(pB0,0),PKW(pB0,2),PKW(pB0,4),PKW(pB0,6)};pw1=(u32x4){PKW(pB0,8),PKW(pB0,10),PKW(pB0,12),PKW(pB0,14)};pw2=(u32x4){PKW(pB1,0),PKW(pB1,2),PKW(pB1,4),PKW(pB1,6)};pw3=(u32x4){PKW(pB1,8),PKW(pB1,10),PKW(pB1,12),PKW(pB1,14)};
    SBAR(); pv(o,vb0+sl_cur,PAF(0),PAF(1),PAF(2),PAF(3)); }
  #undef PKW
  #undef PAF
  #undef VFR
  #undef PIN
  #undef MX3
  #undef GAPA
  #undef GAPB
  #undef EX
  #undef VRD
  #undef KRD
  #undef STEP
  #undef ENDW
  {auto rr=__builtin_amdgcn_permlane32_swap(__float_as_uint(l_reg),__float_as_uint(l_reg),false,false);l_reg=__uint_as_float(rr[0])+__uint_as_float(rr[1]);}
  if(has_sink)l_reg+=__builtin_amdgcn_exp2f(sinkl-mhat);
  if(hi==0)wsf[32+r32]=l_reg;asm volatile("s_waitcnt lgkmcnt(0)":::"memory");
  float rli[16];
  #pragma unroll
  for(int r=0;r<16;++r)rli[r]=__builtin_amdgcn_rcpf(wsf[32+crow(r,hi)]);
  bf16*Ow=Orow0+(long)(wid*QBLK)*OP;
  { bf16*stg=(bf16*)(shm+LDS_OST)+wid*2048;
    #pragma unroll
    for(int r=0;r<16;++r){const int orow=crow(r,hi);
      #pragma unroll
      for(int d0=0;d0<2;++d0)stg[orow*64+d0*32+r32]=(bf16)(cvtpk_s(o[d0][r]*rli[r],0.f)&0xffffu);}
    asm volatile("s_waitcnt lgkmcnt(0)":::"memory");
    #pragma unroll
    for(int i=0;i<4;++i){const int row=i*8+(lane>>3),ch=lane&7; const u32x4 v=*(const u32x4*)(stg+row*64+ch*8); ATTN_STORE16(Ow+(long)row*OP+ch*8,v);} }
  asm volatile("s_waitcnt lgkmcnt(0)\n\ts_barrier":::"memory");
  #undef DMA_K
  #undef KROW
  #undef DMA_V
  #undef CMASK
  #undef START
  #undef RESC
  #undef ROT
}
constexpr int ATTN_LDS_BYTES=LDS_BYTES;
#undef SBAR
#undef WAIT_BAR
}

constexpr int CW_Q = 32768;
__device__ __forceinline__ void attn_item(Ctx& c, int l, int it, int g) {
    const bf16* P = c_P; bf16* MIX = c_ACT; char* shm = (char*)c.lds;
    int b, hq, pc, ocol, NTl, woff = 0, kq0 = 0; size_t qrow; bool sink = false, domask = false;
    if (it < 2) { b = g >> 5; hq = (g >> 3) & 3; const int qb = g & 7; qrow = (size_t)b * TPB + CTXL + qb * 256; pc = it ? PC_C : PC_B; ocol = 512 + it * 256 + hq * 64;
        if (it == 0) NTl = 36;
        else { const int w0 = 4 * qb - 2 > 0 ? 4 * qb - 2 : 0, we = 4 * qb + 5 < 31 ? 4 * qb + 5 : 31; NTl = 4 + we - w0 + 1; woff = w0 * 64; kq0 = (w0 - 4) * 64 - qb * 256; sink = true; domask = true; } }
    else { const int typ = g >> 5; b = (g >> 2) & 7; hq = g & 3; qrow = (size_t)b * TPB; pc = typ ? PC_C : PC_B; ocol = 512 + typ * 256 + hq * 64; NTl = 4; sink = typ == 1; }
    const float sinkl = sink ? c_in(16)[l * 4 + hq] * LOG2E : 0.f;
    const bf16* Kh = P + (size_t)b * TPB * NP + pc + 256 + (hq >> 1) * 64;
    attn_body::attn_unit<8>(P + qrow * NP + pc + hq * 64, Kh, Kh + 128, MIX + qrow * DM + ocol, NTl, woff, kq0, sinkl, sink, domask, shm, c.tid);
}
namespace gdn {
typedef short s16x4 __attribute__((ext_vector_type(4)));
typedef float f32x2_t __attribute__((ext_vector_type(2))); typedef __bf16 bf16x2_t __attribute__((ext_vector_type(2)));
__device__ __forceinline__ unsigned cvtpk(float lo, float hi) { f32x2_t v = {lo, hi}; bf16x2_t b = __builtin_convertvector(v, bf16x2_t); return __builtin_bit_cast(unsigned, b); }
__device__ __forceinline__ s16x4 pack4(const f32x4& v) { unsigned a = cvtpk(v[0], v[1]), b = cvtpk(v[2], v[3]); typedef unsigned u32x2 __attribute__((ext_vector_type(2))); u32x2 u = {a, b}; return __builtin_bit_cast(s16x4, u); }
__device__ __forceinline__ bf16x8 cat44(s16x4 a, s16x4 b) { return (bf16x8){a[0], a[1], a[2], a[3], b[0], b[1], b[2], b[3]}; }
template <int CTRL> __device__ __forceinline__ float dpp(float x) { return __builtin_bit_cast(float, __builtin_amdgcn_mov_dpp(__builtin_bit_cast(int, x), CTRL, 0xf, 0xf, true)); }
__device__ __forceinline__ float xrow16_sum(float x) {
    auto s = __builtin_amdgcn_permlane16_swap(__float_as_uint(x), __float_as_uint(x), false, false);
    x = __uint_as_float(s[0]) + __uint_as_float(s[1]);
    auto t = __builtin_amdgcn_permlane32_swap(__float_as_uint(x), __float_as_uint(x), false, false);
    return __uint_as_float(t[0]) + __uint_as_float(t[1]);
}
__device__ __forceinline__ float wsum64(float x) {
    x += dpp<0xB1>(x); x += dpp<0x4E>(x); x += dpp<0x124>(x); x += dpp<0x128>(x); return xrow16_sum(x);
}
__device__ __forceinline__ float rdlane(float v, int idx) { return __builtin_bit_cast(float, __builtin_amdgcn_readlane(__builtin_bit_cast(int, v), idx)); }
#define GD_MFMA(a, b, c) __builtin_amdgcn_mfma_f32_16x16x32_bf16((a), (b), (c), 0, 0, 0)
#define GD_BAR() asm volatile("s_waitcnt lgkmcnt(0)\n\ts_barrier" ::: "memory")
constexpr int RP = 72, TP = 68;
constexpr int LQS = 0, LKS = 9216, LRT = 18432, LLM = 53248, LAM = 62464, LQD = 71680, LKET = 80896, LWL = 90112, LSTT = 99328, LDG = 108544, LDI = 112640, DIP = 24,
              LGC = 115712, LBETA = 115968, LSC = 116224, LQD2 = 116480, LKET2 = 125696, LDS_END = 134912;
#define GD_BF(off) ((LAS bf16*)(lds + (off)))
#define GD_F(off)  ((LAS float*)(lds + (off)))

__device__ __forceinline__ void gdn_fast_unit(const Ctx& c, int l, int u) {
    LAS unsigned char* lds = c.lds;
    const int d = u & 1, h = (u >> 1) & 7, b = u >> 4, lane0 = c.lane, w = c.wave;
#define GD_LANE() int lane = lane0; float zf_ = 0.f; asm volatile("" : "+v"(lane), "+v"(zf_)); const int g4 = lane >> 4, l15 = lane & 15; (void)g4; (void)l15; (void)zf_
#define GD_Z4 ((f32x4){zf_, zf_, zf_, zf_})
    const bf16* Qn = (const bf16*)c_OG; const float* Gt = c_Gt; bf16* og = c_P + d * 512;
    const float Aexp = __expf(c_in(9)[l * 16 + d * 8 + h]), dtb = c_in(10)[l * 16 + d * 8 + h];
    f32x4 Sacc[4];
    { float zf_ = 0.f; asm volatile("" : "+v"(zf_));
#pragma unroll
    for (int rt = 0; rt < 4; ++rt) Sacc[rt] = GD_Z4; }
    for (int i = c.tid; i < 64 * RP / 2; i += NTHREADS) ((LAS unsigned*)(lds + LSTT))[i] = 0u;
#define GD_GEOM(cc_) const int seg = (cc_) >= 4, len = seg ? SEQ : CTXL, base = b * TPB + (seg ? CTXL : 0), ci = seg ? (cc_) - 4 : (cc_), c0 = d ? len - 64 - 64 * ci : 64 * ci; (void)len
#define GD_LOAD(cc_) do { GD_GEOM(cc_); GD_LANE(); const int tb = d ? c0 + 48 - 16 * (w - 4) : c0 + 16 * (w - 4); \
        _Pragma("unroll") for (int m = 0; m < 16; ++m) { const bf16* pr = Qn + (size_t)(base + tb + m) * 1536 + h * 64 + lane; rq[m] = pr[0]; rk[m] = pr[512]; rv[m] = pr[1024]; } \
        { const int R = base + (d ? c0 + 63 - lane : c0 + lane); rbraw = Gt[(size_t)R * 32 + d * 8 + h]; raraw = Gt[(size_t)R * 32 + 16 + d * 8 + h]; } } while (0)
#define GD_STEP_A(cc_) do { GD_LANE(); const int wl = w - 4, set = (cc_) & 1; \
        _Pragma("unroll") for (int m = 0; m < 16; ++m) asm volatile("" : "+v"(rq[m]), "+v"(rk[m]), "+v"(rv[m])); \
        asm volatile("" : "+v"(rbraw), "+v"(raraw)); \
        const float beta = 1.f / (1.f + __expf(-rbraw)); \
        const float ar = raraw + dtb; const float sp = ar > 20.f ? ar : __logf(1.f + __expf(ar)); \
        float gc = -Aexp * sp; \
        gc += dpp<0x111>(gc); gc += dpp<0x112>(gc); gc += dpp<0x114>(gc); gc += dpp<0x118>(gc); \
        { const float t15 = rdlane(gc, 15), t31 = rdlane(gc, 31), t47 = rdlane(gc, 47); gc += (g4 >= 1 ? t15 : 0.f) + (g4 >= 2 ? t31 : 0.f) + (g4 >= 3 ? t47 : 0.f); } \
        const float gl = rdlane(gc, 63); \
        const float egc = __expf(gc), ekl = __expf(gl - gc), bge = beta * egc; \
        if (wl == 0) { GD_F(LGC)[lane] = gc; GD_F(LBETA)[lane] = beta; if (lane == 0) GD_F(LSC)[set] = __expf(gl); } \
        float ket[16], kg[16], vb[16]; \
        LAS bf16* QDs = GD_BF(set ? LQD2 : LQD); LAS bf16* KETs = GD_BF(set ? LKET2 : LKET); \
        _Pragma("unroll") for (int i = 0; i < 16; ++i) { const int r = d ? 16 * wl + 15 - i : 16 * wl + i; \
            const float q = __builtin_bit_cast(float, rq[i] << 16), k = __builtin_bit_cast(float, rk[i] << 16), v = __builtin_bit_cast(float, rv[i] << 16); \
            GD_BF(LQS)[r * RP + lane] = (bf16)rq[i]; GD_BF(LKS)[r * RP + lane] = (bf16)rk[i]; QDs[r * RP + lane] = (bf16)(cvtpk(q * rdlane(egc, r), 0.f) & 0xffffu); \
            ket[i] = k * rdlane(ekl, r); kg[i] = k * rdlane(bge, r); vb[i] = v * rdlane(beta, r); } \
          \
        _Pragma("unroll") for (int q4 = 0; q4 < 4; ++q4) { f32x4 kv, vv; \
            _Pragma("unroll") for (int e = 0; e < 4; ++e) { kv[e] = d ? kg[15 - 4 * q4 - e] : kg[4 * q4 + e]; vv[e] = d ? vb[15 - 4 * q4 - e] : vb[4 * q4 + e]; } \
            *(LAS f32x4*)(GD_F(LRT) + lane * TP + 16 * wl + 4 * q4) = vv; *(LAS f32x4*)(GD_F(LRT) + (64 + lane) * TP + 16 * wl + 4 * q4) = kv; } \
        _Pragma("unroll") for (int q8 = 0; q8 < 2; ++q8) { unsigned kp[4]; \
            _Pragma("unroll") for (int e = 0; e < 4; ++e) { const float a = d ? ket[15 - 8 * q8 - 2 * e] : ket[8 * q8 + 2 * e], bq = d ? ket[14 - 8 * q8 - 2 * e] : ket[8 * q8 + 2 * e + 1]; kp[e] = cvtpk(a, bq); } \
            *(LAS v4u*)(KETs + lane * RP + 16 * wl + 8 * q8) = (v4u){kp[0], kp[1], kp[2], kp[3]}; } } while (0)
    unsigned rq[16], rk[16], rv[16]; float rbraw = 0.f, raraw = 0.f;
    if (w >= 4) { GD_LOAD(0); GD_STEP_A(0); GD_LOAD(1); }
    GD_BAR();
    for (int cc = 0; cc < 36; ++cc) {
        GD_GEOM(cc);
        const bool store_o = !(seg == 0 && l == NL - 1);
        const int set = cc & 1;
        f32x4 X[4];
        for (int repB_ = 0; repB_ < (DUP == 36 ? 2 : 1); ++repB_) {
        for (int r37_ = 0; r37_ < (DUP == 37 ? 2 : 1); ++r37_) {
            GD_LANE();
            const int mat = w >> 2, ti = w & 3, i = 16 * ti + l15;
            LAS const bf16* Xs = mat ? GD_BF(LQS) : GD_BF(LKS);
            const bf16x8 x0 = *(LAS const bf16x8*)(Xs + i * RP + 8 * g4), x1 = *(LAS const bf16x8*)(Xs + i * RP + 32 + 8 * g4);
            const float gci = GD_F(LGC)[i], bti = mat ? 1.f : -GD_F(LBETA)[i];
            LAS bf16* Out = mat ? GD_BF(LAM) : GD_BF(LLM);
#pragma unroll
            for (int tj = 0; tj < 4; ++tj) {
                f32x4 o4 = GD_Z4;
                if (tj <= ti) {
                    const bf16x8 k0 = *(LAS const bf16x8*)(GD_BF(LKS) + (16 * tj + l15) * RP + 8 * g4), k1 = *(LAS const bf16x8*)(GD_BF(LKS) + (16 * tj + l15) * RP + 32 + 8 * g4);
                    const f32x4 gcj = *(LAS const f32x4*)(GD_F(LGC) + 16 * tj + 4 * g4);
                    f32x4 acc = GD_MFMA(k0, x0, GD_Z4); acc = GD_MFMA(k1, x1, acc);
#pragma unroll
                    for (int r = 0; r < 4; ++r) { const int j = 16 * tj + 4 * g4 + r; const float dec = __expf(fminf(gci - gcj[r], 0.f));
                        const bool keep = mat ? (i >= j) : (i > j); o4[r] = keep ? bti * acc[r] * dec : 0.f; }
                    if (tj == ti && mat == 0) {
#pragma unroll
                        for (int r = 0; r < 4; ++r) GD_F(LDG)[(ti * 16 + 4 * g4 + r) * 16 + l15] = -o4[r]; }
                }
                *(LAS s16x4*)(Out + i * RP + 16 * tj + 4 * g4) = pack4(o4);
            }
        }
        GD_BAR();
        if (w == 0) for (int r38_ = 0; r38_ < (DUP == 38 ? 2 : 1); ++r38_) {
            GD_LANE();
            const int bb = lane >> 4, cc2 = lane & 15; LAS const float* NTr = GD_F(LDG) + bb * 256;
            float x[16];
#pragma unroll
            for (int i = 0; i < 16; ++i) x[i] = (i == cc2) ? 1.f : 0.f;
#pragma unroll
            for (int j = 0; j < 15; ++j) {
                f32x4 n[4];
#pragma unroll
                for (int q = (j + 1) >> 2; q < 4; ++q) n[q] = *(LAS const f32x4*)(NTr + j * 16 + 4 * q);
#pragma unroll
                for (int i = j + 1; i < 16; ++i) x[i] -= n[i >> 2][i & 3] * x[j];
            }
#pragma unroll
            for (int i = 0; i < 16; ++i) GD_BF(LDI)[(bb * 16 + i) * DIP + cc2] = (bf16)(cvtpk(x[i], 0.f) & 0xffffu);
        }
        GD_BAR();
        for (int r39_ = 0; r39_ < (DUP == 39 ? 2 : 1); ++r39_) {
            GD_LANE();
            s16x4 Xp[4]; const s16x4 z4 = (s16x4){0, 0, 0, 0};
            f32x4 Yin[4]; s16x4 la1, la2, lb2, la3, lb3, lc3, di[4];
#pragma unroll
            for (int bb = 0; bb < 4; ++bb) { Yin[bb] = *(LAS const f32x4*)(GD_F(LRT) + (16 * w + l15) * TP + 16 * bb + 4 * g4); di[bb] = *(LAS const s16x4*)(GD_BF(LDI) + (bb * 16 + l15) * DIP + 4 * g4); }
            { LAS const bf16* lr = GD_BF(LLM) + l15 * RP + 4 * g4; la1 = *(LAS const s16x4*)(lr + 16 * RP); la2 = *(LAS const s16x4*)(lr + 32 * RP); lb2 = *(LAS const s16x4*)(lr + 32 * RP + 16);
              la3 = *(LAS const s16x4*)(lr + 48 * RP); lb3 = *(LAS const s16x4*)(lr + 48 * RP + 16); lc3 = *(LAS const s16x4*)(lr + 48 * RP + 32); }
            const f32x4 zero4 = GD_Z4;
            X[0] = GD_MFMA(cat44(di[0], z4), cat44(pack4(Yin[0]), z4), zero4); Xp[0] = pack4(X[0]);
            f32x4 Y = GD_MFMA(cat44(la1, z4), cat44(Xp[0], z4), Yin[1]);
            X[1] = GD_MFMA(cat44(di[1], z4), cat44(pack4(Y), z4), zero4); Xp[1] = pack4(X[1]);
            Y = GD_MFMA(cat44(la2, lb2), cat44(Xp[0], Xp[1]), Yin[2]);
            X[2] = GD_MFMA(cat44(di[2], z4), cat44(pack4(Y), z4), zero4); Xp[2] = pack4(X[2]);
            Y = GD_MFMA(cat44(la3, lb3), cat44(Xp[0], Xp[1]), Yin[3]); Y = GD_MFMA(cat44(lc3, z4), cat44(Xp[2], z4), Y);
            X[3] = GD_MFMA(cat44(di[3], z4), cat44(pack4(Y), z4), zero4);
            if (w >= 4) {
#pragma unroll
                for (int bb = 0; bb < 4; ++bb)
#pragma unroll
                    for (int r = 0; r < 4; ++r) GD_BF(LWL)[(16 * bb + 4 * g4 + r) * RP + 16 * (w - 4) + l15] = (bf16)(cvtpk(-X[bb][r], 0.f) & 0xffffu);
            }
        }
        GD_BAR();
        }
        if (w < 4) { f32x4 Snew[4];
          for (int r40_ = 0; r40_ < (DUP == 40 ? 2 : 1); ++r40_) {
            GD_LANE();
            LAS const bf16* QDs = GD_BF(set ? LQD2 : LQD); LAS const bf16* KETs = GD_BF(set ? LKET2 : LKET);
            const bf16x8 sb0 = *(LAS const bf16x8*)(GD_BF(LSTT) + (16 * w + l15) * RP + 8 * g4), sb1 = *(LAS const bf16x8*)(GD_BF(LSTT) + (16 * w + l15) * RP + 32 + 8 * g4);
            f32x4 Vn[4], O[4];
#pragma unroll
            for (int hp = 0; hp < 2; ++hp) { bf16x8 wf[2][2], qf[2][2];
#pragma unroll
                for (int q = 0; q < 2; ++q) { const int rt = 2 * hp + q; LAS const bf16* wr = GD_BF(LWL) + (16 * rt + l15) * RP + 8 * g4; LAS const bf16* qr = QDs + (16 * rt + l15) * RP + 8 * g4;
                    wf[q][0] = *(LAS const bf16x8*)(wr); wf[q][1] = *(LAS const bf16x8*)(wr + 32); qf[q][0] = *(LAS const bf16x8*)(qr); qf[q][1] = *(LAS const bf16x8*)(qr + 32); }
#pragma unroll
                for (int q = 0; q < 2; ++q) { const int rt = 2 * hp + q; Vn[rt] = GD_MFMA(wf[q][0], sb0, X[rt]); Vn[rt] = GD_MFMA(wf[q][1], sb1, Vn[rt]);
                    O[rt] = GD_MFMA(qf[q][0], sb0, GD_Z4); O[rt] = GD_MFMA(qf[q][1], sb1, O[rt]); } }
            const bf16x8 vp0 = cat44(pack4(Vn[0]), pack4(Vn[1])), vp1 = cat44(pack4(Vn[2]), pack4(Vn[3]));
            const float egl = GD_F(LSC)[set];
#pragma unroll
            for (int hp = 0; hp < 2; ++hp) { bf16x8 af[2][2], kf[2][2];
#pragma unroll
                for (int q = 0; q < 2; ++q) { const int rt = 2 * hp + q; LAS const bf16* ar = GD_BF(LAM) + (16 * rt + l15) * RP + 4 * g4; LAS const bf16* kr = KETs + (16 * rt + l15) * RP + 4 * g4;
                    af[q][0] = cat44(*(LAS const s16x4*)(ar), *(LAS const s16x4*)(ar + 16)); af[q][1] = cat44(*(LAS const s16x4*)(ar + 32), *(LAS const s16x4*)(ar + 48));
                    kf[q][0] = cat44(*(LAS const s16x4*)(kr), *(LAS const s16x4*)(kr + 16)); kf[q][1] = cat44(*(LAS const s16x4*)(kr + 32), *(LAS const s16x4*)(kr + 48)); }
#pragma unroll
                for (int q = 0; q < 2; ++q) { const int rt = 2 * hp + q; O[rt] = GD_MFMA(af[q][0], vp0, O[rt]); O[rt] = GD_MFMA(af[q][1], vp1, O[rt]);
                    f32x4 S2 = Sacc[rt] * egl; S2 = GD_MFMA(kf[q][0], vp0, S2); S2 = GD_MFMA(kf[q][1], vp1, S2); Snew[rt] = S2; } }
            if (store_o) {
#pragma unroll
                for (int rt = 0; rt < 4; ++rt)
#pragma unroll
                    for (int r = 0; r < 4; ++r) { const int i = 16 * rt + 4 * g4 + r; const int R = base + (d ? c0 + 63 - i : c0 + i); og[(size_t)R * NP + h * 64 + 16 * w + l15] = (bf16)(cvtpk(O[rt][r], 0.f) & 0xffffu); }
            }
          }
          { GD_LANE();
#pragma unroll
          for (int rt = 0; rt < 4; ++rt) { Sacc[rt] = Snew[rt]; *(LAS s16x4*)(GD_BF(LSTT) + (16 * w + l15) * RP + 16 * rt + 4 * g4) = pack4(Snew[rt]); } }
        } else if (cc + 1 < 36) {
            for (int repA_ = 0; repA_ < (DUP == 35 ? 2 : 1); ++repA_) GD_STEP_A(cc + 1);
            if (cc + 2 < 36) GD_LOAD(cc + 2);
        }
        GD_BAR();
    }
#undef GD_GEOM
#undef GD_LOAD
#undef GD_STEP_A
#undef GD_LANE
#undef GD_Z4
}
#undef GD_BF
#undef GD_F
}

__device__ __forceinline__ void gdn_qkv_phase(Ctx& c, int l) {
    const bf16* P = c_P; bf16* Qn = (bf16*)c_OG; const int lane = c.lane;
    const float* cw = c_in(8) + (size_t)l * 5 * 1536;
    for (int it = c.gw; it < (NT / 8) * GH; it += c.NGW) {
        const int h = it & 7, blk = it >> 3, R0 = blk * 8; const int b = R0 / TPB, tp0 = R0 - b * TPB; const bool isctx = tp0 < CTXL;
        const int len = isctx ? CTXL : SEQ, base = b * TPB + (isctx ? 0 : CTXL), tb = tp0 - (isctx ? 0 : CTXL);
        unsigned rq[12], rk[12], rv[12];
#pragma unroll
        for (int m = 0; m < 12; ++m) { int tok = tb - 2 + m; tok = tok < 0 ? 0 : (tok >= len ? len - 1 : tok); const bf16* pr = P + (size_t)(base + tok) * NP + h * 64 + lane; rq[m] = pr[0]; rk[m] = pr[512]; rv[m] = pr[1024]; }
        float wq[5], wk[5], wv[5];
#pragma unroll
        for (int j = 0; j < 5; ++j) { wq[j] = cw[j * 1536 + h * 64 + lane]; wk[j] = cw[j * 1536 + 512 + h * 64 + lane]; wv[j] = cw[j * 1536 + 1024 + h * 64 + lane]; }
        float xq[12], xk[12], xv[12];
#pragma unroll
        for (int m = 0; m < 12; ++m) { const int tok = tb - 2 + m; const float vm = (tok >= 0 && tok < len) ? 1.f : 0.f;
            xq[m] = __builtin_bit_cast(float, rq[m] << 16) * vm; xk[m] = __builtin_bit_cast(float, rk[m] << 16) * vm; xv[m] = __builtin_bit_cast(float, rv[m] << 16) * vm; }
#pragma unroll
        for (int i = 0; i < 8; ++i) { float aq = 0.f, ak = 0.f, av = 0.f;
#pragma unroll
            for (int j = 0; j < 5; ++j) { aq += wq[j] * xq[i + j]; ak += wk[j] * xk[i + j]; av += wv[j] * xv[i + j]; }
            const float yq = aq * __builtin_amdgcn_rcpf(1.f + __expf(-aq)), yk = ak * __builtin_amdgcn_rcpf(1.f + __expf(-ak)), yv = av * __builtin_amdgcn_rcpf(1.f + __expf(-av));
            const float sq = gdn::wsum64(yq * yq), sk = gdn::wsum64(yk * yk);
            bf16* o = Qn + (size_t)(R0 + i) * 1536 + h * 64 + lane;
            const unsigned pq = gdn::cvtpk(yq * rsqrtf(sq + 1e-6f) * 0.125f, yk * rsqrtf(sk + 1e-6f)), pv = gdn::cvtpk(yv, 0.f);
            o[0] = (bf16)(pq & 0xffffu); o[512] = (bf16)(pq >> 16); o[1024] = (bf16)(pv & 0xffffu); }
    }
}

__device__ __forceinline__ void mixer_phase(Ctx& c, int l, int rep = 0) {
    unsigned* ctr = (unsigned*)(c.A->ws + WS_CTL) + CW_Q + 128 * l + 64 * rep;
    volatile LAS unsigned* slot = (volatile LAS unsigned*)(c.lds + MISC_OFF) + 16;
    const int nitems = (128 + 512 + (l == 0 ? 64 : 0)) * (DUP == 33 ? 2 : 1);
    for (;;) {
        if (c.tid == 0) slot[0] = __hip_atomic_fetch_add(ctr, 1u, __ATOMIC_RELAXED, __HIP_MEMORY_SCOPE_AGENT);
        __syncthreads();
        int item = __builtin_amdgcn_readfirstlane((int)slot[0]);
        __syncthreads();
        if (item >= nitems) break;
        if (DUP == 33) item >>= 1;
        Ctx ci = c;
        { int w_ = c.wave; asm volatile("" : "+s"(w_)); int l_; asm volatile("v_mbcnt_lo_u32_b32 %0, -1, 0\n\tv_mbcnt_hi_u32_b32 %0, -1, %0" : "=v"(l_)); ci.wave = w_; ci.lane = l_; ci.tid = w_ * 64 + l_; }
        if (item < 128) gdn::gdn_fast_unit(ci, l, item);
        else { const int a = item - 128; attn_item(ci, l, a < 256 ? 0 : (a < 512 ? 1 : 2), a & 255); }
    }
}

__device__ __forceinline__ void gdn_combine_phase(Ctx& c, int l) {
    const float* gn = c_in(11) + l * 64; const bf16* P = c_P; bf16* MIX = c_ACT; const int lane = c.lane;
    const f32x4 g0 = *(const f32x4*)(gn + 8 * (lane & 7)), g1 = *(const f32x4*)(gn + 8 * (lane & 7) + 4);
    for (int R = c.gw; R < NT; R += c.NGW) {
        if (l == NL - 1 && (R % TPB) < CTXL) continue;
        const bf16x8 of = *(const bf16x8*)(P + (size_t)R * NP + 8 * lane), ob = *(const bf16x8*)(P + (size_t)R * NP + 512 + 8 * lane);
        const bf16x8 zr = *(const bf16x8*)(P + (size_t)R * NP + PC_Z + 8 * lane);
        f32x4 v0, v1;
#pragma unroll
        for (int e = 0; e < 4; ++e) { v0[e] = bfs2f(of[e]) + bfs2f(ob[e]); v1[e] = bfs2f(of[4 + e]) + bfs2f(ob[4 + e]); }
        float ss = (v0[0] * v0[0] + v0[1] * v0[1]) + (v0[2] * v0[2] + v0[3] * v0[3]) + (v1[0] * v1[0] + v1[1] * v1[1]) + (v1[2] * v1[2] + v1[3] * v1[3]);
        ss += lane_xor(ss, 1, lane); ss += lane_xor(ss, 2, lane); ss += lane_xor(ss, 4, lane);
        const float rstd = rsqrtf(ss * (1.f / 64.f) + RMS_EPS);
        float y[8];
#pragma unroll
        for (int e = 0; e < 8; ++e) y[e] = (e < 4 ? v0[e] * g0[e] : v1[e - 4] * g1[e - 4]) * rstd * siluf(bfs2f(zr[e]));
        v4u o; o.x = pk2(y[0], y[1]); o.y = pk2(y[2], y[3]); o.z = pk2(y[4], y[5]); o.w = pk2(y[6], y[7]);
        *(v4u*)(MIX + (size_t)R * DM + 8 * lane) = o;
    }
}

__global__ void __launch_bounds__(NTHREADS, 2) mk_fwd(Args args) {
    extern __shared__ __attribute__((aligned(16))) unsigned char lds_raw[];
    typedef const __attribute__((address_space(4))) Args* KArgs;
    int wave_sgpr, lo, hi; unsigned char* ws;
    XcdBarrier bar;
    {
        const int tid0 = threadIdx.x; wave_sgpr = __builtin_amdgcn_readfirstlane(tid0 >> 6);
        KArgs A0 = (KArgs)__builtin_amdgcn_kernarg_segment_ptr();
        ws = A0->ws; lo = A0->ph_lo; hi = A0->ph_hi;
        LAS unsigned char* l0 = (LAS unsigned char*)lds_raw;
        for (int u = tid0; u < (LDS_BYTES - 131072) / 4; u += NTHREADS) ((LAS unsigned*)(l0 + 131072))[u] = 0u;
        __syncthreads();
        unsigned* barw = (unsigned*)(ws + WS_CTL) + CW_BAR + A0->li * XCD_BAR_WORDS;
        bar.bar = barw; bar.x = 0; bar.st = nullptr;
        if (hi - lo > 1) bar = xcd_barrier_post(barw, (volatile LAS unsigned*)(l0 + MISC_OFF) + 8, tid0 == 0);
    }
#ifndef ONLY
#define ONLY -1
#endif
#define EN(k) (ONLY < 0 || ONLY == (k))
#define PHASE(k, ...) do { const int k_ = (k); if (lo <= k_ && k_ < hi) { Ctx c; \
        { KArgs ap_ = (KArgs)__builtin_amdgcn_kernarg_segment_ptr(); asm volatile("" : "+s"(ap_)); c.A = ap_; } \
        { int w_ = wave_sgpr; asm volatile("" : "+s"(w_)); int l_; asm volatile("v_mbcnt_lo_u32_b32 %0, -1, 0\n\tv_mbcnt_hi_u32_b32 %0, -1, %0" : "=v"(l_)); \
          c.wave = w_; c.lane = l_; c.tid = w_ * 64 + l_; c.G = gridDim.x; c.bx = blockIdx.x; c.gw = c.bx * NWAVES + w_; c.NGW = c.G * NWAVES; c.lds = (LAS unsigned char*)lds_raw; } \
        { __VA_ARGS__ } if (DUP >= 0 && DUP != 5 && DUP != 8 && DUP != 2 && DUP != 3 && DUP == (k_ == 0 ? 10 : (k_ - 1) % 9)) { if (k_ > 0) __syncthreads(); __VA_ARGS__ } \
        if (k_ + 1 < hi) { xcd_barrier(bar, c.tid == 0); if (DUP == 20) xcd_barrier(bar, c.tid == 0); } } } while (0)
    PHASE(0, if (EN(10)) conv_weights(c, 0); __syncthreads(); if (EN(11)) ada_mod_phase(c););
#pragma unroll 1
    for (int l = 0; l < NL; ++l) {
        const int p0 = 1 + 9 * l; const bool last = (l == NL - 1);
        PHASE(p0 + 0, if (EN(0)) { if (l > 0) { conv_weights(c, l); __syncthreads(); } norm_phase(c, l, 0); });
        PHASE(p0 + 1, if (EN(1)) { pg8::Gemm g{c_ACT, c_Win_t, NT, NPG, DM, DM}; pg8::RowOrder S; S.init(NPG, c.G, c.bx, false); pg8::EpiInProjG E{c_P, c_Gt};
                  pg8::gemm_phase<pg8::EpiInProjG, pg8::RowOrder, true, true>(c.lds, g, S, E, c.tid); });
        PHASE(p0 + 2, if (EN(2)) { for (int rep_ = 0; rep_ < (DUP == 2 ? 2 : 1); ++rep_) attn_prep_phase(c, l, rep_ > 0); gdn_qkv_phase(c, l); });
        PHASE(p0 + 3, if (EN(3)) { for (int rep_ = 0; rep_ < (DUP == 3 ? 2 : 1); ++rep_) { if (rep_) xcd_barrier(bar, c.tid == 0); mixer_phase(c, l, rep_); __syncthreads(); } });
        PHASE(p0 + 4, if (EN(4)) gdn_combine_phase(c, l););
        PHASE(p0 + 5, if (EN(5)) { for (int rep_ = 0; rep_ < (DUP == 5 ? 2 : 1); ++rep_) { pg8::Gemm g{c_ACT, c_Wout_t, NT, DM, DM, DM}; pg8::RowOrder S; S.init(DM, c.G, c.bx, last);
                  pg8::EpiGateRes E{c_XSC, c_out, rep_ ? (const float*)(c.A->ws + WS_CTL + 512 * 1024) : c_MOD + (size_t)l * 9 * NMODC + 2 * DM};
                  pg8::gemm_phase<pg8::EpiGateRes, pg8::RowOrder, true, true>(c.lds, g, S, E, c.tid); } });
        PHASE(p0 + 6, if (EN(6)) norm_phase(c, l, 1););
        PHASE(p0 + 7, if (EN(7)) { pg8::Gemm g{c_ACT, c_W1_t, NT, DFF, DM, DM}; pg8::RowOrder S; S.init(DFF, c.G, c.bx, last); pg8::EpiBf16<2> E{c_H, DFF, nullptr, 0, 0, 1.f};
                  pg8::gemm_phase<pg8::EpiBf16<2>, pg8::RowOrder, true, true>(c.lds, g, S, E, c.tid); });
        PHASE(p0 + 8, if (EN(8)) { for (int rep_ = 0; rep_ < (DUP == 8 ? 2 : 1); ++rep_) {
                { pg8::Gemm g{c_H, c_W2_t, NT, DM, DFF, DFF}; pg8::RowOrder S; S.init(DM, c.G, c.bx, true);
                  pg8::EpiGateRes E{c_XSC, c_out, rep_ ? (const float*)(c.A->ws + WS_CTL + 512 * 1024) : c_MOD + (size_t)l * 9 * NMODC + 5 * DM};
                  pg8::gemm_phase<pg8::EpiGateRes, pg8::RowOrder, true, true>(c.lds, g, S, E, c.tid); }
                if (!last) { __syncthreads();
                  pg8::Gemm g{c_H, c_W2_t, NT, DM, DFF / 4, DFF}; pg8::CtxSplitOrder S; S.init(c.G, c.bx, 4, DFF); pg8::EpiSlab E{(float*)(c.A->ws + WS_SLAB), 4, DFF / 4};
                  pg8::gemm_phase<pg8::EpiSlab, pg8::CtxSplitOrder, true, true>(c.lds, g, S, E, c.tid); } } });
    }
}

#if !MIXER_IN_MAIN
__global__ void __launch_bounds__(NTHREADS, 2) mixer_k(Args args, int l) {
    extern __shared__ __attribute__((aligned(16))) unsigned char lds_raw2[];
    Ctx c; c.A = (const __attribute__((address_space(4))) Args*)__builtin_amdgcn_kernarg_segment_ptr();
    c.tid = threadIdx.x; c.lane = c.tid & 63; c.wave = __builtin_amdgcn_readfirstlane(c.tid >> 6); c.G = gridDim.x; c.bx = blockIdx.x; c.gw = c.bx * NWAVES + c.wave; c.NGW = c.G * NWAVES; c.lds = (LAS unsigned char*)lds_raw2;
    if (c.wave == 0 && c.bx < 128) gdn_naive_unit(c, l, c.bx, (LAS float*)c.lds);
}
#endif
extern "C" void kernel_launch(void* const* d_in, const int* in_sizes, int n_in, void* d_out, int out_size, void* d_ws, size_t ws_size, hipStream_t stream) {
    static int grid = 0;
    if (grid == 0) {
        if (n_in != 21 || out_size != NB * SEQ * DM || ws_size < WS_END) { fprintf(stderr, "kernel_launch: unexpected problem (n_in %d out %d ws %zu)\n", n_in, out_size, ws_size); grid = -1; return; }
        int dev = 0, cus = 0;
        if (hipGetDevice(&dev) != hipSuccess || hipDeviceGetAttribute(&cus, hipDeviceAttributeMultiprocessorCount, dev) != hipSuccess) { grid = -1; return; }
        if (hipFuncSetAttribute((const void*)mk_fwd, hipFuncAttributeMaxDynamicSharedMemorySize, LDS_BYTES) != hipSuccess) { fprintf(stderr, "kernel_launch: hipFuncSetAttribute failed\n"); grid = -1; return; }
        int per_cu = 0;
        if (hipOccupancyMaxActiveBlocksPerMultiprocessor(&per_cu, (const void*)mk_fwd, NTHREADS, LDS_BYTES) != hipSuccess || per_cu < 1) fprintf(stderr, "kernel_launch: occupancy query says %d\n", per_cu);
        (void)hipGetLastError();
        grid = cus;
    }
    if (grid < 0) return;
    if (hipMemsetAsync((char*)d_ws + WS_CTL, 0, CTL_ZERO_BYTES, stream) != hipSuccess) return;
    Args a{};
    for (int i = 0; i < 21; ++i) a.in[i] = (const float*)d_in[i];
    a.out = (float*)d_out; a.ws = (unsigned char*)d_ws;
#if MK_ONE_LAUNCH && MIXER_IN_MAIN
    a.ph_lo = 0; a.ph_hi = NPHASES; a.li = 0;
    hipLaunchKernelGGL(mk_fwd, dim3(grid), dim3(NTHREADS), LDS_BYTES, stream, a);
#elif MK_ONE_LAUNCH
    (void)hipFuncSetAttribute((const void*)mixer_k, hipFuncAttributeMaxDynamicSharedMemorySize, LDS_BYTES);
    for (int l = 0; l < NL; ++l) {
        a.ph_lo = l == 0 ? 0 : 1 + 9 * l - 6; a.ph_hi = 1 + 9 * l + 3; a.li = l;
        hipLaunchKernelGGL(mk_fwd, dim3(grid), dim3(NTHREADS), LDS_BYTES, stream, a);
        hipLaunchKernelGGL(mixer_k, dim3(grid), dim3(NTHREADS), LDS_BYTES, stream, a, l);
    }
    a.ph_lo = 1 + 9 * (NL - 1) + 3; a.ph_hi = NPHASES; a.li = NL;
    hipLaunchKernelGGL(mk_fwd, dim3(grid), dim3(NTHREADS), LDS_BYTES, stream, a);
#else
    for (int ph = 0; ph < NPHASES; ++ph) { a.ph_lo = ph; a.ph_hi = ph + 1; a.li = ph;
        hipLaunchKernelGGL(mk_fwd, dim3(grid), dim3(NTHREADS), LDS_BYTES, stream, a); }
#endif
}
```

Measured before the change: 1.748 ms.

## Rework GDN chunk scan LDS staging, vectorize conv, split-K context out-projection

```diff
diff --git a/kernel.hip b/kernel.hip
--- a/kernel.hip
+++ b/kernel.hip
@@ -7,6 +7,7 @@
 typedef unsigned short bf16;
 typedef short bf16x8 __attribute__((ext_vector_type(8)));
 typedef float f32x4 __attribute__((ext_vector_type(4)));
+typedef float f32x2v __attribute__((ext_vector_type(2)));
 typedef float f32x16 __attribute__((ext_vector_type(16)));
 typedef unsigned v4u __attribute__((ext_vector_type(4)));
 typedef GAS unsigned gu32;
@@ -57,7 +58,7 @@
 
 constexpr int LDS_BYTES = 147456;
 constexpr int MISC_OFF = LDS_BYTES - 512;
-static_assert(134912 <= MISC_OFF, "GDN LDS map");
+static_assert(91712 <= MISC_OFF, "GDN LDS map");
 
 __device__ __forceinline__ unsigned f2bf(float f) { unsigned u = __builtin_bit_cast(unsigned, f); return (u + 0x7fffu + ((u >> 16) & 1u)) >> 16; }
 __device__ __forceinline__ unsigned pk2(float lo, float hi) { return f2bf(lo) | (f2bf(hi) << 16); }
@@ -239,8 +240,9 @@
         f32x4 v[4]; float ss = 0.f;
 #pragma unroll
         for (int j = 0; j < 4; ++j) v[j] = xr[64 * j];
-        if (which == 0 && l > 0 && tp < CTXL) {
-            const float* gm = c_MOD + (size_t)((l - 1) * 9 + 8) * NMODC + 5 * DM; const float* slab = (const float*)(c.A->ws + WS_SLAB);
+        if (tp < CTXL && ((which == 0 && l > 0) || (which == 1 && l < NL - 1))) {
+            const float* gm = which == 0 ? c_MOD + (size_t)((l - 1) * 9 + 8) * NMODC + 5 * DM : c_MOD + (size_t)(l * 9 + 8) * NMODC + 2 * DM;
+            const float* slab = (const float*)(c.A->ws + (which == 0 ? WS_SLAB : WS_OG));
 #pragma unroll
             for (int j = 0; j < 4; ++j) { const float* sp = slab + ((size_t)((b * 4 + j) * 4) << 16) + tp * 256 + 4 * c.lane; f32x4 a = *(const f32x4*)sp;
 #pragma unroll
@@ -930,9 +932,9 @@
 __device__ __forceinline__ float rdlane(float v, int idx) { return __builtin_bit_cast(float, __builtin_amdgcn_readlane(__builtin_bit_cast(int, v), idx)); }
 #define GD_MFMA(a, b, c) __builtin_amdgcn_mfma_f32_16x16x32_bf16((a), (b), (c), 0, 0, 0)
 #define GD_BAR() asm volatile("s_waitcnt lgkmcnt(0)\n\ts_barrier" ::: "memory")
-constexpr int RP = 72, TP = 68;
-constexpr int LQS = 0, LKS = 9216, LRT = 18432, LLM = 53248, LAM = 62464, LQD = 71680, LKET = 80896, LWL = 90112, LSTT = 99328, LDG = 108544, LDI = 112640, DIP = 24,
-              LGC = 115712, LBETA = 115968, LSC = 116224, LQD2 = 116480, LKET2 = 125696, LDS_END = 134912;
+constexpr int RP = 72;
+constexpr int LQS = 0  , LKS = 18432, LVS = 27648, LLM = 36864, LAM = 46080, LKET = 55296, LWL = 64512, LSTT = 73728, LDG = 82944, LDI = 87040, DIP = 24,
+              LGC = 90112, LBETA = 90368, LEKL = 90624, LBGE = 90880, LEGC = 91136  , LSC = 91648, LDS_END = 91712;
 #define GD_BF(off) ((LAS bf16*)(lds + (off)))
 #define GD_F(off)  ((LAS float*)(lds + (off)))
 
@@ -941,6 +943,8 @@
     const int d = u & 1, h = (u >> 1) & 7, b = u >> 4, lane0 = c.lane, w = c.wave;
 #define GD_LANE() int lane = lane0; float zf_ = 0.f; asm volatile("" : "+v"(lane), "+v"(zf_)); const int g4 = lane >> 4, l15 = lane & 15; (void)g4; (void)l15; (void)zf_
 #define GD_Z4 ((f32x4){zf_, zf_, zf_, zf_})
+#define GD_IDENT(par_) ({ const unsigned hit_ = (g4 == 2 * (par_) + (l15 >> 3)) ? (0x3F80u << (16 * (l15 & 1))) : 0u; const int dw_ = (l15 & 7) >> 1; \
+        const v4u id_ = (v4u){dw_ == 0 ? hit_ : 0u, dw_ == 1 ? hit_ : 0u, dw_ == 2 ? hit_ : 0u, dw_ == 3 ? hit_ : 0u}; __builtin_bit_cast(bf16x8, id_); })
     const bf16* Qn = (const bf16*)c_OG; const float* Gt = c_Gt; bf16* og = c_P + d * 512;
     const float Aexp = __expf(c_in(9)[l * 16 + d * 8 + h]), dtb = c_in(10)[l * 16 + d * 8 + h];
     f32x4 Sacc[4];
@@ -949,34 +953,24 @@
     for (int rt = 0; rt < 4; ++rt) Sacc[rt] = GD_Z4; }
     for (int i = c.tid; i < 64 * RP / 2; i += NTHREADS) ((LAS unsigned*)(lds + LSTT))[i] = 0u;
 #define GD_GEOM(cc_) const int seg = (cc_) >= 4, len = seg ? SEQ : CTXL, base = b * TPB + (seg ? CTXL : 0), ci = seg ? (cc_) - 4 : (cc_), c0 = d ? len - 64 - 64 * ci : 64 * ci; (void)len
-#define GD_LOAD(cc_) do { GD_GEOM(cc_); GD_LANE(); const int tb = d ? c0 + 48 - 16 * (w - 4) : c0 + 16 * (w - 4); \
-        _Pragma("unroll") for (int m = 0; m < 16; ++m) { const bf16* pr = Qn + (size_t)(base + tb + m) * 1536 + h * 64 + lane; rq[m] = pr[0]; rk[m] = pr[512]; rv[m] = pr[1024]; } \
-        { const int R = base + (d ? c0 + 63 - lane : c0 + lane); rbraw = Gt[(size_t)R * 32 + d * 8 + h]; raraw = Gt[(size_t)R * 32 + 16 + d * 8 + h]; } } while (0)
-#define GD_STEP_A(cc_) do { GD_LANE(); const int wl = w - 4, set = (cc_) & 1; \
-        _Pragma("unroll") for (int m = 0; m < 16; ++m) asm volatile("" : "+v"(rq[m]), "+v"(rk[m]), "+v"(rv[m])); \
-        asm volatile("" : "+v"(rbraw), "+v"(raraw)); \
-        const float beta = 1.f / (1.f + __expf(-rbraw)); \
-        const float ar = raraw + dtb; const float sp = ar > 20.f ? ar : __logf(1.f + __expf(ar)); \
-        float gc = -Aexp * sp; \
-        gc += dpp<0x111>(gc); gc += dpp<0x112>(gc); gc += dpp<0x114>(gc); gc += dpp<0x118>(gc); \
-        { const float t15 = rdlane(gc, 15), t31 = rdlane(gc, 31), t47 = rdlane(gc, 47); gc += (g4 >= 1 ? t15 : 0.f) + (g4 >= 2 ? t31 : 0.f) + (g4 >= 3 ? t47 : 0.f); } \
-        const float gl = rdlane(gc, 63); \
-        const float egc = __expf(gc), ekl = __expf(gl - gc), bge = beta * egc; \
-        if (wl == 0) { GD_F(LGC)[lane] = gc; GD_F(LBETA)[lane] = beta; if (lane == 0) GD_F(LSC)[set] = __expf(gl); } \
-        float ket[16], kg[16], vb[16]; \
-        LAS bf16* QDs = GD_BF(set ? LQD2 : LQD); LAS bf16* KETs = GD_BF(set ? LKET2 : LKET); \
-        _Pragma("unroll") for (int i = 0; i < 16; ++i) { const int r = d ? 16 * wl + 15 - i : 16 * wl + i; \
-            const float q = __builtin_bit_cast(float, rq[i] << 16), k = __builtin_bit_cast(float, rk[i] << 16), v = __builtin_bit_cast(float, rv[i] << 16); \
-            GD_BF(LQS)[r * RP + lane] = (bf16)rq[i]; GD_BF(LKS)[r * RP + lane] = (bf16)rk[i]; QDs[r * RP + lane] = (bf16)(cvtpk(q * rdlane(egc, r), 0.f) & 0xffffu); \
-            ket[i] = k * rdlane(ekl, r); kg[i] = k * rdlane(bge, r); vb[i] = v * rdlane(beta, r); } \
-          \
-        _Pragma("unroll") for (int q4 = 0; q4 < 4; ++q4) { f32x4 kv, vv; \
-            _Pragma("unroll") for (int e = 0; e < 4; ++e) { kv[e] = d ? kg[15 - 4 * q4 - e] : kg[4 * q4 + e]; vv[e] = d ? vb[15 - 4 * q4 - e] : vb[4 * q4 + e]; } \
-            *(LAS f32x4*)(GD_F(LRT) + lane * TP + 16 * wl + 4 * q4) = vv; *(LAS f32x4*)(GD_F(LRT) + (64 + lane) * TP + 16 * wl + 4 * q4) = kv; } \
-        _Pragma("unroll") for (int q8 = 0; q8 < 2; ++q8) { unsigned kp[4]; \
-            _Pragma("unroll") for (int e = 0; e < 4; ++e) { const float a = d ? ket[15 - 8 * q8 - 2 * e] : ket[8 * q8 + 2 * e], bq = d ? ket[14 - 8 * q8 - 2 * e] : ket[8 * q8 + 2 * e + 1]; kp[e] = cvtpk(a, bq); } \
-            *(LAS v4u*)(KETs + lane * RP + 16 * wl + 8 * q8) = (v4u){kp[0], kp[1], kp[2], kp[3]}; } } while (0)
-    unsigned rq[16], rk[16], rv[16]; float rbraw = 0.f, raraw = 0.f;
+#define GD_LOAD(cc_) do { GD_GEOM(cc_); GD_LANE(); \
+        _Pragma("unroll") for (int jj = 0; jj < 2; ++jj) { const int r = 16 * (w - 4) + (lane >> 3) + 8 * jj; const bf16* pr = Qn + (size_t)(base + (d ? c0 + 63 - r : c0 + r)) * 1536 + h * 64 + 8 * (lane & 7); \
+            rq[jj] = *(const v4u*)pr; rk[jj] = *(const v4u*)(pr + 512); rv[jj] = *(const v4u*)(pr + 1024); } \
+        if (w == 4) { const int R = base + (d ? c0 + 63 - lane : c0 + lane); rbraw = Gt[(size_t)R * 32 + d * 8 + h]; raraw = Gt[(size_t)R * 32 + 16 + d * 8 + h]; } } while (0)
+#define GD_STEP_A(cc_) do { GD_LANE(); const int set = (cc_) & 1; \
+        asm volatile("" : "+v"(rq[0]), "+v"(rq[1]), "+v"(rk[0]), "+v"(rk[1]), "+v"(rv[0]), "+v"(rv[1])); \
+        _Pragma("unroll") for (int jj = 0; jj < 2; ++jj) { const int r = 16 * (w - 4) + (lane >> 3) + 8 * jj, o_ = r * RP + 8 * (lane & 7); \
+            *(LAS v4u*)(GD_BF(LQS) + set * (64 * RP) + o_) = rq[jj]; *(LAS v4u*)(GD_BF(LKS) + o_) = rk[jj]; *(LAS v4u*)(GD_BF(LVS) + o_) = rv[jj]; } \
+        if (w == 4) { asm volatile("" : "+v"(rbraw), "+v"(raraw)); \
+            const float beta = 1.f / (1.f + __expf(-rbraw)); \
+            const float ar = raraw + dtb; const float sp = ar > 20.f ? ar : __logf(1.f + __expf(ar)); \
+            float gc = -Aexp * sp; \
+            gc += dpp<0x111>(gc); gc += dpp<0x112>(gc); gc += dpp<0x114>(gc); gc += dpp<0x118>(gc); \
+            { const float t15 = rdlane(gc, 15), t31 = rdlane(gc, 31), t47 = rdlane(gc, 47); gc += (g4 >= 1 ? t15 : 0.f) + (g4 >= 2 ? t31 : 0.f) + (g4 >= 3 ? t47 : 0.f); } \
+            const float gl = rdlane(gc, 63); const float egc = __expf(gc); \
+            GD_F(LGC)[lane] = gc; GD_F(LBETA)[lane] = beta; GD_F(LEKL)[lane] = __expf(gl - gc); GD_F(LBGE)[lane] = beta * egc; GD_F(LEGC)[set * 64 + lane] = egc; \
+            if (lane == 0) GD_F(LSC)[set] = __expf(gl); } } while (0)
+    v4u rq[2], rk[2], rv[2]; float rbraw = 0.f, raraw = 0.f;
     if (w >= 4) { GD_LOAD(0); GD_STEP_A(0); GD_LOAD(1); }
     GD_BAR();
     for (int cc = 0; cc < 36; ++cc) {
@@ -984,11 +978,10 @@
         const bool store_o = !(seg == 0 && l == NL - 1);
         const int set = cc & 1;
         f32x4 X[4];
-        for (int repB_ = 0; repB_ < (DUP == 36 ? 2 : 1); ++repB_) {
-        for (int r37_ = 0; r37_ < (DUP == 37 ? 2 : 1); ++r37_) {
+        {
             GD_LANE();
             const int mat = w >> 2, ti = w & 3, i = 16 * ti + l15;
-            LAS const bf16* Xs = mat ? GD_BF(LQS) : GD_BF(LKS);
+            LAS const bf16* Xs = mat ? GD_BF(LQS) + set * (64 * RP) : GD_BF(LKS);
             const bf16x8 x0 = *(LAS const bf16x8*)(Xs + i * RP + 8 * g4), x1 = *(LAS const bf16x8*)(Xs + i * RP + 32 + 8 * g4);
             const float gci = GD_F(LGC)[i], bti = mat ? 1.f : -GD_F(LBETA)[i];
             LAS bf16* Out = mat ? GD_BF(LAM) : GD_BF(LLM);
@@ -1008,42 +1001,47 @@
                 }
                 *(LAS s16x4*)(Out + i * RP + 16 * tj + 4 * g4) = pack4(o4);
             }
+            { const int tt = w >> 1, ks = w & 1; const bf16x8 kf = *(LAS const bf16x8*)(GD_BF(LKS) + (16 * tt + l15) * RP + 32 * ks + 8 * g4);
+              const f32x4 ek = *(LAS const f32x4*)(GD_F(LEKL) + 16 * tt + 4 * g4);
+#pragma unroll
+              for (int par = 0; par < 2; ++par) { const f32x4 kt = GD_MFMA(kf, GD_IDENT(par), GD_Z4) * ek;
+                  *(LAS s16x4*)(GD_BF(LKET) + (32 * ks + 16 * par + l15) * RP + 16 * tt + 4 * g4) = pack4(kt); } }
         }
         GD_BAR();
-        if (w == 0) for (int r38_ = 0; r38_ < (DUP == 38 ? 2 : 1); ++r38_) {
+        if (w == 0) {
             GD_LANE();
             const int bb = lane >> 4, cc2 = lane & 15; LAS const float* NTr = GD_F(LDG) + bb * 256;
             float x[16];
 #pragma unroll
             for (int i = 0; i < 16; ++i) x[i] = (i == cc2) ? 1.f : 0.f;
-#pragma unroll
-            for (int j = 0; j < 15; ++j) {
-                f32x4 n[4];
-#pragma unroll
-                for (int q = (j + 1) >> 2; q < 4; ++q) n[q] = *(LAS const f32x4*)(NTr + j * 16 + 4 * q);
-#pragma unroll
-                for (int i = j + 1; i < 16; ++i) x[i] -= n[i >> 2][i & 3] * x[j];
-            }
+#define GD_ELIM(J0, J1) { f32x4 n[(J1 - J0 + 1) * 4]; \
+            _Pragma("unroll") for (int j = J0; j <= J1; ++j) _Pragma("unroll") for (int q = (j + 1) >> 2; q < 4; ++q) n[(j - J0) * 4 + q] = *(LAS const f32x4*)(NTr + j * 16 + 4 * q); \
+            asm volatile("s_waitcnt lgkmcnt(0)" ::: "memory"); \
+            _Pragma("unroll") for (int j = J0; j <= J1; ++j) _Pragma("unroll") for (int i = j + 1; i < 16; ++i) x[i] -= n[(j - J0) * 4 + (i >> 2)][i & 3] * x[j]; }
+            GD_ELIM(0, 6) GD_ELIM(7, 14)
+#undef GD_ELIM
 #pragma unroll
             for (int i = 0; i < 16; ++i) GD_BF(LDI)[(bb * 16 + i) * DIP + cc2] = (bf16)(cvtpk(x[i], 0.f) & 0xffffu);
         }
         GD_BAR();
-        for (int r39_ = 0; r39_ < (DUP == 39 ? 2 : 1); ++r39_) {
+        {
             GD_LANE();
             s16x4 Xp[4]; const s16x4 z4 = (s16x4){0, 0, 0, 0};
             f32x4 Yin[4]; s16x4 la1, la2, lb2, la3, lb3, lc3, di[4];
-#pragma unroll
-            for (int bb = 0; bb < 4; ++bb) { Yin[bb] = *(LAS const f32x4*)(GD_F(LRT) + (16 * w + l15) * TP + 16 * bb + 4 * g4); di[bb] = *(LAS const s16x4*)(GD_BF(LDI) + (bb * 16 + l15) * DIP + 4 * g4); }
+            { const int cw = w & 3; LAS const bf16* Src = (w < 4 ? GD_BF(LVS) : GD_BF(LKS)) + l15 * RP + 32 * (cw >> 1) + 8 * g4; LAS const float* Sc = GD_F(w < 4 ? LBETA : LBGE) + 4 * g4;
+              const bf16x8 idn = GD_IDENT(cw & 1);
+#pragma unroll
+              for (int bb = 0; bb < 4; ++bb) { Yin[bb] = GD_MFMA(*(LAS const bf16x8*)(Src + 16 * bb * RP), idn, GD_Z4) * *(LAS const f32x4*)(Sc + 16 * bb);
+                  di[bb] = *(LAS const s16x4*)(GD_BF(LDI) + (bb * 16 + l15) * DIP + 4 * g4); } }
             { LAS const bf16* lr = GD_BF(LLM) + l15 * RP + 4 * g4; la1 = *(LAS const s16x4*)(lr + 16 * RP); la2 = *(LAS const s16x4*)(lr + 32 * RP); lb2 = *(LAS const s16x4*)(lr + 32 * RP + 16);
               la3 = *(LAS const s16x4*)(lr + 48 * RP); lb3 = *(LAS const s16x4*)(lr + 48 * RP + 16); lc3 = *(LAS const s16x4*)(lr + 48 * RP + 32); }
-            const f32x4 zero4 = GD_Z4;
-            X[0] = GD_MFMA(cat44(di[0], z4), cat44(pack4(Yin[0]), z4), zero4); Xp[0] = pack4(X[0]);
+            X[0] = GD_MFMA(cat44(di[0], z4), cat44(pack4(Yin[0]), z4), GD_Z4); Xp[0] = pack4(X[0]);
             f32x4 Y = GD_MFMA(cat44(la1, z4), cat44(Xp[0], z4), Yin[1]);
-            X[1] = GD_MFMA(cat44(di[1], z4), cat44(pack4(Y), z4), zero4); Xp[1] = pack4(X[1]);
+            X[1] = GD_MFMA(cat44(di[1], z4), cat44(pack4(Y), z4), GD_Z4); Xp[1] = pack4(X[1]);
             Y = GD_MFMA(cat44(la2, lb2), cat44(Xp[0], Xp[1]), Yin[2]);
-            X[2] = GD_MFMA(cat44(di[2], z4), cat44(pack4(Y), z4), zero4); Xp[2] = pack4(X[2]);
+            X[2] = GD_MFMA(cat44(di[2], z4), cat44(pack4(Y), z4), GD_Z4); Xp[2] = pack4(X[2]);
             Y = GD_MFMA(cat44(la3, lb3), cat44(Xp[0], Xp[1]), Yin[3]); Y = GD_MFMA(cat44(lc3, z4), cat44(Xp[2], z4), Y);
-            X[3] = GD_MFMA(cat44(di[3], z4), cat44(pack4(Y), z4), zero4);
+            X[3] = GD_MFMA(cat44(di[3], z4), cat44(pack4(Y), z4), GD_Z4);
             if (w >= 4) {
 #pragma unroll
                 for (int bb = 0; bb < 4; ++bb)
@@ -1052,44 +1050,41 @@
             }
         }
         GD_BAR();
-        }
-        if (w < 4) { f32x4 Snew[4];
-          for (int r40_ = 0; r40_ < (DUP == 40 ? 2 : 1); ++r40_) {
+        if (w < 4) {
             GD_LANE();
-            LAS const bf16* QDs = GD_BF(set ? LQD2 : LQD); LAS const bf16* KETs = GD_BF(set ? LKET2 : LKET);
+            LAS const bf16* Qs = GD_BF(LQS) + set * (64 * RP);
             const bf16x8 sb0 = *(LAS const bf16x8*)(GD_BF(LSTT) + (16 * w + l15) * RP + 8 * g4), sb1 = *(LAS const bf16x8*)(GD_BF(LSTT) + (16 * w + l15) * RP + 32 + 8 * g4);
             f32x4 Vn[4], O[4];
 #pragma unroll
-            for (int hp = 0; hp < 2; ++hp) { bf16x8 wf[2][2], qf[2][2];
-#pragma unroll
-                for (int q = 0; q < 2; ++q) { const int rt = 2 * hp + q; LAS const bf16* wr = GD_BF(LWL) + (16 * rt + l15) * RP + 8 * g4; LAS const bf16* qr = QDs + (16 * rt + l15) * RP + 8 * g4;
-                    wf[q][0] = *(LAS const bf16x8*)(wr); wf[q][1] = *(LAS const bf16x8*)(wr + 32); qf[q][0] = *(LAS const bf16x8*)(qr); qf[q][1] = *(LAS const bf16x8*)(qr + 32); }
+            for (int hp = 0; hp < 2; ++hp) { bf16x8 wf[2][2], qf[2][2]; f32x4 eg[2];
+#pragma unroll
+                for (int q = 0; q < 2; ++q) { const int rt = 2 * hp + q; LAS const bf16* wr = GD_BF(LWL) + (16 * rt + l15) * RP + 8 * g4; LAS const bf16* qr = Qs + (16 * rt + l15) * RP + 8 * g4;
+                    wf[q][0] = *(LAS const bf16x8*)(wr); wf[q][1] = *(LAS const bf16x8*)(wr + 32); qf[q][0] = *(LAS const bf16x8*)(qr); qf[q][1] = *(LAS const bf16x8*)(qr + 32);
+                    eg[q] = *(LAS const f32x4*)(GD_F(LEGC) + set * 64 + 16 * rt + 4 * g4); }
 #pragma unroll
                 for (int q = 0; q < 2; ++q) { const int rt = 2 * hp + q; Vn[rt] = GD_MFMA(wf[q][0], sb0, X[rt]); Vn[rt] = GD_MFMA(wf[q][1], sb1, Vn[rt]);
-                    O[rt] = GD_MFMA(qf[q][0], sb0, GD_Z4); O[rt] = GD_MFMA(qf[q][1], sb1, O[rt]); } }
+                    f32x4 t = GD_MFMA(qf[q][0], sb0, GD_Z4); t = GD_MFMA(qf[q][1], sb1, t); O[rt] = t * eg[q]; } }
             const bf16x8 vp0 = cat44(pack4(Vn[0]), pack4(Vn[1])), vp1 = cat44(pack4(Vn[2]), pack4(Vn[3]));
             const float egl = GD_F(LSC)[set];
 #pragma unroll
             for (int hp = 0; hp < 2; ++hp) { bf16x8 af[2][2], kf[2][2];
 #pragma unroll
-                for (int q = 0; q < 2; ++q) { const int rt = 2 * hp + q; LAS const bf16* ar = GD_BF(LAM) + (16 * rt + l15) * RP + 4 * g4; LAS const bf16* kr = KETs + (16 * rt + l15) * RP + 4 * g4;
+                for (int q = 0; q < 2; ++q) { const int rt = 2 * hp + q; LAS const bf16* ar = GD_BF(LAM) + (16 * rt + l15) * RP + 4 * g4; LAS const bf16* kr = GD_BF(LKET) + (16 * rt + l15) * RP + 4 * g4;
                     af[q][0] = cat44(*(LAS const s16x4*)(ar), *(LAS const s16x4*)(ar + 16)); af[q][1] = cat44(*(LAS const s16x4*)(ar + 32), *(LAS const s16x4*)(ar + 48));
                     kf[q][0] = cat44(*(LAS const s16x4*)(kr), *(LAS const s16x4*)(kr + 16)); kf[q][1] = cat44(*(LAS const s16x4*)(kr + 32), *(LAS const s16x4*)(kr + 48)); }
 #pragma unroll
                 for (int q = 0; q < 2; ++q) { const int rt = 2 * hp + q; O[rt] = GD_MFMA(af[q][0], vp0, O[rt]); O[rt] = GD_MFMA(af[q][1], vp1, O[rt]);
-                    f32x4 S2 = Sacc[rt] * egl; S2 = GD_MFMA(kf[q][0], vp0, S2); S2 = GD_MFMA(kf[q][1], vp1, S2); Snew[rt] = S2; } }
+                    f32x4 S2 = Sacc[rt] * egl; S2 = GD_MFMA(kf[q][0], vp0, S2); S2 = GD_MFMA(kf[q][1], vp1, S2); Sacc[rt] = S2; } }
+#pragma unroll
+            for (int rt = 0; rt < 4; ++rt) *(LAS s16x4*)(GD_BF(LSTT) + (16 * w + l15) * RP + 16 * rt + 4 * g4) = pack4(Sacc[rt]);
             if (store_o) {
 #pragma unroll
                 for (int rt = 0; rt < 4; ++rt)
 #pragma unroll
                     for (int r = 0; r < 4; ++r) { const int i = 16 * rt + 4 * g4 + r; const int R = base + (d ? c0 + 63 - i : c0 + i); og[(size_t)R * NP + h * 64 + 16 * w + l15] = (bf16)(cvtpk(O[rt][r], 0.f) & 0xffffu); }
             }
-          }
-          { GD_LANE();
-#pragma unroll
-          for (int rt = 0; rt < 4; ++rt) { Sacc[rt] = Snew[rt]; *(LAS s16x4*)(GD_BF(LSTT) + (16 * w + l15) * RP + 16 * rt + 4 * g4) = pack4(Snew[rt]); } }
         } else if (cc + 1 < 36) {
-            for (int repA_ = 0; repA_ < (DUP == 35 ? 2 : 1); ++repA_) GD_STEP_A(cc + 1);
+            GD_STEP_A(cc + 1);
             if (cc + 2 < 36) GD_LOAD(cc + 2);
         }
         GD_BAR();
@@ -1099,6 +1094,7 @@
 #undef GD_STEP_A
 #undef GD_LANE
 #undef GD_Z4
+#undef GD_IDENT
 }
 #undef GD_BF
 #undef GD_F
@@ -1107,28 +1103,36 @@
 __device__ __forceinline__ void gdn_qkv_phase(Ctx& c, int l) {
     const bf16* P = c_P; bf16* Qn = (bf16*)c_OG; const int lane = c.lane;
     const float* cw = c_in(8) + (size_t)l * 5 * 1536;
-    for (int it = c.gw; it < (NT / 8) * GH; it += c.NGW) {
-        const int h = it & 7, blk = it >> 3, R0 = blk * 8; const int b = R0 / TPB, tp0 = R0 - b * TPB; const bool isctx = tp0 < CTXL;
+    for (int it = c.gw; it < (NT / 8) * 4; it += c.NGW) {
+        const int hp = it & 3, blk = it >> 2, R0 = blk * 8; const int b = R0 / TPB, tp0 = R0 - b * TPB; const bool isctx = tp0 < CTXL;
         const int len = isctx ? CTXL : SEQ, base = b * TPB + (isctx ? 0 : CTXL), tb = tp0 - (isctx ? 0 : CTXL);
+        const int col = hp * 128 + 2 * lane;
         unsigned rq[12], rk[12], rv[12];
 #pragma unroll
-        for (int m = 0; m < 12; ++m) { int tok = tb - 2 + m; tok = tok < 0 ? 0 : (tok >= len ? len - 1 : tok); const bf16* pr = P + (size_t)(base + tok) * NP + h * 64 + lane; rq[m] = pr[0]; rk[m] = pr[512]; rv[m] = pr[1024]; }
-        float wq[5], wk[5], wv[5];
-#pragma unroll
-        for (int j = 0; j < 5; ++j) { wq[j] = cw[j * 1536 + h * 64 + lane]; wk[j] = cw[j * 1536 + 512 + h * 64 + lane]; wv[j] = cw[j * 1536 + 1024 + h * 64 + lane]; }
-        float xq[12], xk[12], xv[12];
+        for (int m = 0; m < 12; ++m) { int tok = tb - 2 + m; tok = tok < 0 ? 0 : (tok >= len ? len - 1 : tok); const unsigned* pr = (const unsigned*)(P + (size_t)(base + tok) * NP + col); rq[m] = pr[0]; rk[m] = pr[256]; rv[m] = pr[512]; }
+        f32x2v wq[5], wk[5], wv[5];
+#pragma unroll
+        for (int j = 0; j < 5; ++j) { wq[j] = *(const f32x2v*)(cw + j * 1536 + col); wk[j] = *(const f32x2v*)(cw + j * 1536 + 512 + col); wv[j] = *(const f32x2v*)(cw + j * 1536 + 1024 + col); }
+        f32x2v xq[12], xk[12], xv[12];
 #pragma unroll
         for (int m = 0; m < 12; ++m) { const int tok = tb - 2 + m; const float vm = (tok >= 0 && tok < len) ? 1.f : 0.f;
-            xq[m] = __builtin_bit_cast(float, rq[m] << 16) * vm; xk[m] = __builtin_bit_cast(float, rk[m] << 16) * vm; xv[m] = __builtin_bit_cast(float, rv[m] << 16) * vm; }
-#pragma unroll
-        for (int i = 0; i < 8; ++i) { float aq = 0.f, ak = 0.f, av = 0.f;
-#pragma unroll
-            for (int j = 0; j < 5; ++j) { aq += wq[j] * xq[i + j]; ak += wk[j] * xk[i + j]; av += wv[j] * xv[i + j]; }
-            const float yq = aq * __builtin_amdgcn_rcpf(1.f + __expf(-aq)), yk = ak * __builtin_amdgcn_rcpf(1.f + __expf(-ak)), yv = av * __builtin_amdgcn_rcpf(1.f + __expf(-av));
-            const float sq = gdn::wsum64(yq * yq), sk = gdn::wsum64(yk * yk);
-            bf16* o = Qn + (size_t)(R0 + i) * 1536 + h * 64 + lane;
-            const unsigned pq = gdn::cvtpk(yq * rsqrtf(sq + 1e-6f) * 0.125f, yk * rsqrtf(sk + 1e-6f)), pv = gdn::cvtpk(yv, 0.f);
-            o[0] = (bf16)(pq & 0xffffu); o[512] = (bf16)(pq >> 16); o[1024] = (bf16)(pv & 0xffffu); }
+            xq[m] = (f32x2v){__builtin_bit_cast(float, rq[m] << 16), __builtin_bit_cast(float, rq[m] & 0xffff0000u)} * vm;
+            xk[m] = (f32x2v){__builtin_bit_cast(float, rk[m] << 16), __builtin_bit_cast(float, rk[m] & 0xffff0000u)} * vm;
+            xv[m] = (f32x2v){__builtin_bit_cast(float, rv[m] << 16), __builtin_bit_cast(float, rv[m] & 0xffff0000u)} * vm; }
+#pragma unroll
+        for (int i = 0; i < 8; ++i) { f32x2v aq = wq[0] * xq[i], ak = wk[0] * xk[i], av = wv[0] * xv[i];
+#pragma unroll
+            for (int j = 1; j < 5; ++j) { aq += wq[j] * xq[i + j]; ak += wk[j] * xk[i + j]; av += wv[j] * xv[i + j]; }
+            f32x2v yq, yk, yv;
+#pragma unroll
+            for (int e = 0; e < 2; ++e) { yq[e] = aq[e] * __builtin_amdgcn_rcpf(1.f + __expf(-aq[e])); yk[e] = ak[e] * __builtin_amdgcn_rcpf(1.f + __expf(-ak[e])); yv[e] = av[e] * __builtin_amdgcn_rcpf(1.f + __expf(-av[e])); }
+            float sq = yq[0] * yq[0] + yq[1] * yq[1], sk = yk[0] * yk[0] + yk[1] * yk[1];
+            sq += gdn::dpp<0xB1>(sq); sk += gdn::dpp<0xB1>(sk); sq += gdn::dpp<0x4E>(sq); sk += gdn::dpp<0x4E>(sk); sq += gdn::dpp<0x124>(sq); sk += gdn::dpp<0x124>(sk); sq += gdn::dpp<0x128>(sq); sk += gdn::dpp<0x128>(sk);
+            { auto s1 = __builtin_amdgcn_permlane16_swap(__float_as_uint(sq), __float_as_uint(sq), false, false); sq = __uint_as_float(s1[0]) + __uint_as_float(s1[1]);
+              auto s2 = __builtin_amdgcn_permlane16_swap(__float_as_uint(sk), __float_as_uint(sk), false, false); sk = __uint_as_float(s2[0]) + __uint_as_float(s2[1]); }
+            const float rq_ = rsqrtf(sq + 1e-6f) * 0.125f, rk_ = rsqrtf(sk + 1e-6f);
+            unsigned* o = (unsigned*)(Qn + (size_t)(R0 + i) * 1536 + col);
+            o[0] = gdn::cvtpk(yq[0] * rq_, yq[1] * rq_); o[256] = gdn::cvtpk(yk[0] * rk_, yk[1] * rk_); o[512] = gdn::cvtpk(yv[0], yv[1]); }
     }
 }
 
@@ -1204,12 +1208,16 @@
         PHASE(p0 + 0, if (EN(0)) { if (l > 0) { conv_weights(c, l); __syncthreads(); } norm_phase(c, l, 0); });
         PHASE(p0 + 1, if (EN(1)) { pg8::Gemm g{c_ACT, c_Win_t, NT, NPG, DM, DM}; pg8::RowOrder S; S.init(NPG, c.G, c.bx, false); pg8::EpiInProjG E{c_P, c_Gt};
                   pg8::gemm_phase<pg8::EpiInProjG, pg8::RowOrder, true, true>(c.lds, g, S, E, c.tid); });
-        PHASE(p0 + 2, if (EN(2)) { for (int rep_ = 0; rep_ < (DUP == 2 ? 2 : 1); ++rep_) attn_prep_phase(c, l, rep_ > 0); gdn_qkv_phase(c, l); });
+        PHASE(p0 + 2, if (EN(2)) { for (int rep_ = 0; rep_ < (DUP == 2 ? 2 : 1); ++rep_) attn_prep_phase(c, l, rep_ > 0); for (int r41_ = 0; r41_ < (DUP == 41 ? 2 : 1); ++r41_) gdn_qkv_phase(c, l); });
         PHASE(p0 + 3, if (EN(3)) { for (int rep_ = 0; rep_ < (DUP == 3 ? 2 : 1); ++rep_) { if (rep_) xcd_barrier(bar, c.tid == 0); mixer_phase(c, l, rep_); __syncthreads(); } });
         PHASE(p0 + 4, if (EN(4)) gdn_combine_phase(c, l););
-        PHASE(p0 + 5, if (EN(5)) { for (int rep_ = 0; rep_ < (DUP == 5 ? 2 : 1); ++rep_) { pg8::Gemm g{c_ACT, c_Wout_t, NT, DM, DM, DM}; pg8::RowOrder S; S.init(DM, c.G, c.bx, last);
+        PHASE(p0 + 5, if (EN(5)) { for (int rep_ = 0; rep_ < (DUP == 5 ? 2 : 1); ++rep_) {
+                { pg8::Gemm g{c_ACT, c_Wout_t, NT, DM, DM, DM}; pg8::RowOrder S; S.init(DM, c.G, c.bx, true);
                   pg8::EpiGateRes E{c_XSC, c_out, rep_ ? (const float*)(c.A->ws + WS_CTL + 512 * 1024) : c_MOD + (size_t)l * 9 * NMODC + 2 * DM};
-                  pg8::gemm_phase<pg8::EpiGateRes, pg8::RowOrder, true, true>(c.lds, g, S, E, c.tid); } });
+                  pg8::gemm_phase<pg8::EpiGateRes, pg8::RowOrder, true, true>(c.lds, g, S, E, c.tid); }
+                if (!last) { __syncthreads();
+                  pg8::Gemm g{c_ACT, c_Wout_t, NT, DM, DM / 4, DM}; pg8::CtxSplitOrder S; S.init(c.G, c.bx, 4, DM); pg8::EpiSlab E{c_OG, 4, DM / 4};
+                  pg8::gemm_phase<pg8::EpiSlab, pg8::CtxSplitOrder, true, true>(c.lds, g, S, E, c.tid); } } });
         PHASE(p0 + 6, if (EN(6)) norm_phase(c, l, 1););
         PHASE(p0 + 7, if (EN(7)) { pg8::Gemm g{c_ACT, c_W1_t, NT, DFF, DM, DM}; pg8::RowOrder S; S.init(DFF, c.G, c.bx, last); pg8::EpiBf16<2> E{c_H, DFF, nullptr, 0, 0, 1.f};
                   pg8::gemm_phase<pg8::EpiBf16<2>, pg8::RowOrder, true, true>(c.lds, g, S, E, c.tid); });
```

New measurement: 1.578 ms. 1.11x faster.
